# Kernel optimization log

Hardware: AMD Instinct MI355X
Metric: run time of the kernel (lower is better)

## Reference

```python
"""Two-layer interleaved hybrid decoder trunk (causal).

Layer 0: macaron half-step SwiGLU -> Griffin recurrent block (RG-LRU) -> macaron half-step SwiGLU.
Layer 1: macaron half-step SwiGLU -> LongNet-style mixture of dilated sliding-window attentions
         (QK-norm, shared T5 relative-position bias, groups merged by softmax denominators) -> half-step SwiGLU.
Input  x: (BATCH, SEQ, D_MODEL) float32.  Output: (BATCH, SEQ, D_MODEL).
"""
import math
import jax, jax.numpy as jnp
from jax import lax

D_MODEL = 1024
BATCH = 8
SEQ = 2048
DEPTH = 2

N_MIXERS = 2
N_A_LAYERS = (DEPTH + 1) // 2
N_B_LAYERS = DEPTH // 2
RMS_EPS = 1e-6

D_FF = 2816
FFN_RES = 0.5

D_RNN = 1280
N_RNN_BLOCKS = 10
RNN_BLOCK = D_RNN // N_RNN_BLOCKS
CONV_WIDTH = 4
LRU_C = 8.0

HEAD_DIM = 64
HEADS_PER_GROUP = D_MODEL // HEAD_DIM
DILATION_GROUPS = ((128, 1), (512, 4), (2048, 16))
N_GROUPS = len(DILATION_GROUPS)
N_ATT_HEADS = N_GROUPS * HEADS_PER_GROUP
QKV_WIDTH = 3 * N_ATT_HEADS * HEAD_DIM
ATT_OUT_WIDTH = HEADS_PER_GROUP * HEAD_DIM
N_BUCKETS = 32
MAX_DISTANCE = 2048


def rms_norm(x, g):
    xf = x.astype(jnp.float32)
    y = xf * lax.rsqrt(jnp.mean(xf * xf, axis=-1, keepdims=True) + RMS_EPS)
    return (y * g.astype(jnp.float32)).astype(x.dtype)


def swiglu(x, w_in, w_out):
    gate, up = jnp.split(x @ w_in, 2, axis=-1)
    return (jax.nn.silu(gate) * up) @ w_out


def rglru_mixer(x, w_in, conv_w, conv_b, w_a, b_a, w_x, b_x, lam, w_out):
    B, S, _ = x.shape
    gate, u = jnp.split(x @ w_in, 2, axis=-1)
    up = jnp.pad(u, ((0, 0), (CONV_WIDTH - 1, 0), (0, 0)))
    conv = conv_b
    for k in range(CONV_WIDTH):
        conv = conv + up[:, k:k + S] * conv_w[k]
    uf = conv.astype(jnp.float32)
    ub = uf.reshape(B, S, N_RNN_BLOCKS, RNN_BLOCK)
    r = jax.nn.sigmoid(jnp.einsum('bsnc,ncd->bsnd', ub, w_a.astype(jnp.float32)).reshape(B, S, D_RNN) + b_a.astype(jnp.float32))
    i = jax.nn.sigmoid(jnp.einsum('bsnc,ncd->bsnd', ub, w_x.astype(jnp.float32)).reshape(B, S, D_RNN) + b_x.astype(jnp.float32))
    log_a = -LRU_C * r * jax.nn.softplus(-lam.astype(jnp.float32))
    a = jnp.exp(log_a)
    b = jnp.sqrt(-jnp.expm1(2.0 * log_a)) * (i * uf)

    def combine(left, right):
        a1, b1 = left
        a2, b2 = right
        return a1 * a2, a2 * b1 + b2

    _, h = lax.associative_scan(combine, (a, b), axis=1)
    y = h.astype(x.dtype) * jax.nn.gelu(gate)
    return y @ w_out


def t5_causal_bucket(dist):
    max_exact = N_BUCKETS // 2
    n = jnp.maximum(dist, 0)
    nf = jnp.maximum(n, 1).astype(jnp.float32)
    large = max_exact + (jnp.log(nf / max_exact) / math.log(MAX_DISTANCE / max_exact) * (N_BUCKETS - max_exact)).astype(jnp.int32)
    large = jnp.minimum(large, N_BUCKETS - 1)
    return jnp.where(n < max_exact, n, large)


def dilated_group(q, k, v, bias_tbl, window, dilation):
    B, S, H, Dh = q.shape
    d = dilation
    blk = window // dilation
    span = d * blk
    Sp = ((S + span - 1) // span) * span
    pad = ((0, 0), (0, Sp - S), (0, 0), (0, 0))
    L = Sp // d
    nb = L // blk

    def to_sub(t):
        t = jnp.pad(t, pad).reshape(B, L, d, H, Dh).transpose(0, 2, 1, 3, 4)
        return t.reshape(B, d, nb, blk, H, Dh)

    def with_prev(t):
        prev = jnp.pad(t, ((0, 0), (0, 0), (1, 0), (0, 0), (0, 0), (0, 0)))[:, :, :-1]
        return jnp.concatenate([prev, t], axis=3)

    qs = to_sub(q).astype(jnp.float32)
    ks = with_prev(to_sub(k)).astype(jnp.float32)
    vs = with_prev(to_sub(v))
    scores = jnp.einsum('brnqhc,brnkhc->brnhqk', qs, ks) * (HEAD_DIM ** -0.5)

    qi = jnp.arange(blk)[:, None]
    kj = jnp.arange(2 * blk)[None, :]
    dist = qi - kj + blk
    band = (dist >= 0) & (dist <= blk)
    key_exists = (jnp.arange(nb)[:, None, None] > 0) | (kj[None] >= blk)
    mask = (band[None] & key_exists)[:, None]
    bias = bias_tbl.astype(jnp.float32)[t5_causal_bucket(dist * d)].transpose(2, 0, 1)
    scores = jnp.where(mask, scores + bias, -jnp.inf)
    lse = jax.nn.logsumexp(scores, axis=-1)
    p = jnp.exp(scores - lse[..., None])
    o = jnp.einsum('brnhqk,brnkhc->brnqhc', p, vs.astype(jnp.float32))
    o = o.reshape(B, d, L, H, Dh).transpose(0, 2, 1, 3, 4).reshape(B, Sp, H, Dh)[:, :S]
    lse = lse.transpose(0, 1, 2, 4, 3).reshape(B, d, L, H).transpose(0, 2, 1, 3).reshape(B, Sp, H)[:, :S]
    return o, lse


def dilated_attention(x, w_qkv, q_gain, k_gain, rel_bias, w_o):
    B, S, _ = x.shape
    qkv = (x @ w_qkv).reshape(B, S, 3, N_GROUPS, HEADS_PER_GROUP, HEAD_DIM)
    q = rms_norm(qkv[:, :, 0], q_gain)
    k = rms_norm(qkv[:, :, 1], k_gain)
    v = qkv[:, :, 2]
    outs, lses = [], []
    for g, (window, dilation) in enumerate(DILATION_GROUPS):
        tbl = rel_bias[:, g * HEADS_PER_GROUP:(g + 1) * HEADS_PER_GROUP]
        o, lse = dilated_group(q[:, :, g], k[:, :, g], v[:, :, g], tbl, window, dilation)
        outs.append(o)
        lses.append(lse)
    wts = jax.nn.softmax(jnp.stack(lses, axis=0), axis=0)
    o = jnp.einsum('gbsh,gbshc->bshc', wts, jnp.stack(outs, axis=0))
    return o.reshape(B, S, ATT_OUT_WIDTH).astype(x.dtype) @ w_o


def setup_inputs(seed: int = 0) -> dict:
    key = jax.random.key(seed)
    ks = jax.random.split(key, 24)
    nrm = jax.random.normal
    f32 = jnp.float32
    x = nrm(ks[0], (BATCH, SEQ, D_MODEL), f32)
    norm_g = 1.0 + 0.05 * nrm(ks[1], (DEPTH, 3, D_MODEL), f32)
    ffn_w_in = nrm(ks[2], (DEPTH, 2, D_MODEL, 2 * D_FF), f32) * D_MODEL ** -0.5
    ffn_w_out = nrm(ks[3], (DEPTH, 2, D_FF, D_MODEL), f32) * D_FF ** -0.5
    rnn_w_in = nrm(ks[4], (N_A_LAYERS, D_MODEL, 2 * D_RNN), f32) * D_MODEL ** -0.5
    rnn_conv_w = nrm(ks[5], (N_A_LAYERS, CONV_WIDTH, D_RNN), f32) * CONV_WIDTH ** -0.5
    rnn_conv_b = 0.02 * nrm(ks[6], (N_A_LAYERS, D_RNN), f32)
    rnn_w_a = nrm(ks[7], (N_A_LAYERS, N_RNN_BLOCKS, RNN_BLOCK, RNN_BLOCK), f32) * RNN_BLOCK ** -0.5
    rnn_b_a = 0.02 * nrm(ks[8], (N_A_LAYERS, D_RNN), f32)
    rnn_w_x = nrm(ks[9], (N_A_LAYERS, N_RNN_BLOCKS, RNN_BLOCK, RNN_BLOCK), f32) * RNN_BLOCK ** -0.5
    rnn_b_x = 0.02 * nrm(ks[10], (N_A_LAYERS, D_RNN), f32)
    a_c = jax.random.uniform(ks[11], (N_A_LAYERS, D_RNN), f32, 0.9, 0.999)
    a_base = a_c ** (1.0 / LRU_C)
    rnn_lambda = jnp.log(a_base) - jnp.log1p(-a_base)
    rnn_w_out = nrm(ks[12], (N_A_LAYERS, D_RNN, D_MODEL), f32) * D_RNN ** -0.5
    att_w_qkv = nrm(ks[13], (N_B_LAYERS, D_MODEL, QKV_WIDTH), f32) * D_MODEL ** -0.5
    att_q_gain = 1.0 + 0.05 * nrm(ks[14], (N_B_LAYERS, HEAD_DIM), f32)
    att_k_gain = 1.0 + 0.05 * nrm(ks[15], (N_B_LAYERS, HEAD_DIM), f32)
    att_w_o = nrm(ks[16], (N_B_LAYERS, ATT_OUT_WIDTH, D_MODEL), f32) * ATT_OUT_WIDTH ** -0.5
    rel_bias = 0.5 * nrm(ks[17], (N_BUCKETS, N_ATT_HEADS), f32)
    return {'x': x, 'norm_g': norm_g, 'ffn_w_in': ffn_w_in, 'ffn_w_out': ffn_w_out,
            'rnn_w_in': rnn_w_in, 'rnn_conv_w': rnn_conv_w, 'rnn_conv_b': rnn_conv_b,
            'rnn_w_a': rnn_w_a, 'rnn_b_a': rnn_b_a, 'rnn_w_x': rnn_w_x, 'rnn_b_x': rnn_b_x,
            'rnn_lambda': rnn_lambda, 'rnn_w_out': rnn_w_out,
            'att_w_qkv': att_w_qkv, 'att_q_gain': att_q_gain, 'att_k_gain': att_k_gain,
            'att_w_o': att_w_o, 'rel_bias': rel_bias}


def reference(x, norm_g, ffn_w_in, ffn_w_out, rnn_w_in, rnn_conv_w, rnn_conv_b,
              rnn_w_a, rnn_b_a, rnn_w_x, rnn_b_x, rnn_lambda, rnn_w_out,
              att_w_qkv, att_q_gain, att_k_gain, att_w_o, rel_bias):
    for layer in range(DEPTH):
        g = norm_g[layer]
        x = x + FFN_RES * swiglu(rms_norm(x, g[0]), ffn_w_in[layer, 0], ffn_w_out[layer, 0])
        h = rms_norm(x, g[1])
        j = layer // N_MIXERS
        if layer % N_MIXERS == 0:
            x = x + rglru_mixer(h, rnn_w_in[j], rnn_conv_w[j], rnn_conv_b[j], rnn_w_a[j], rnn_b_a[j],
                                rnn_w_x[j], rnn_b_x[j], rnn_lambda[j], rnn_w_out[j])
        else:
            x = x + dilated_attention(h, att_w_qkv[j], att_q_gain[j], att_k_gain[j], rel_bias, att_w_o[j])
        x = x + FFN_RES * swiglu(rms_norm(x, g[2]), ffn_w_in[layer, 1], ffn_w_out[layer, 1])
    return x
```

## Files before the change

kernel.hip:

```cpp
#include <hip/hip_runtime.h>
#include <cstdio>
#include <cstdint>

#ifndef SINGLE_LAUNCH
#define SINGLE_LAUNCH 1
#endif

namespace pg8 {
#define PG8_LAS __attribute__((address_space(3)))
typedef unsigned short bf16_t;
typedef short bf16x8 __attribute__((ext_vector_type(8)));
typedef float f32x4 __attribute__((ext_vector_type(4)));
typedef unsigned u32x4 __attribute__((ext_vector_type(4)));
constexpr int BM = 256, BK = 64, HALF = 128, HTB = HALF * BK * 2, STAGE_BYTES = 8 * HTB, NXCD = 8, WGM = 8;

__host__ __device__ __forceinline__ int lds_byte(int r, int c) { return (r >> 3) * 1024 + (r & 7) * 128 + ((((c >> 3) ^ (r & 7)) & 7) << 4) + (c & 7) * 2; }
__host__ __device__ __forceinline__ void stage_rc(int b, int& R, int& C) { const int sidx = b / 1024, w = b % 1024, rowin = w / 128, pch = (w % 128) / 16; R = sidx * 8 + rowin; C = ((pch ^ rowin) & 7) * 8; }
__host__ __device__ __forceinline__ int perm32(int rho) { const int n = rho >> 4, i = rho & 15; return 8 * (i >> 2) + 4 * n + (i & 3); }

struct Unit { int pm, pn; };
struct Gemm { const bf16_t* A; const bf16_t* Bt; int M, N, K; };

struct StaticOrder {
    int nM, nN, nwg, G, c;
    __host__ __device__ void init(int M, int N, int G_, int c_) { nM = M / BM; nN = N / BM; nwg = nM * nN; G = G_; c = c_; }
    __host__ __device__ bool next(int i, Unit& u) const {
        const long L = (long)i * G + c; if (L >= nwg) return false;
        int wgid = (int)L; { const int q = nwg / NXCD, r = nwg % NXCD, xcd = wgid % NXCD, off = wgid / NXCD; wgid = (xcd < r ? xcd * (q + 1) : r * (q + 1) + (xcd - r) * q) + off; }
        const int nig = WGM * nN, gid = wgid / nig, fm = gid * WGM, gsz = (nM - fm) < WGM ? (nM - fm) : WGM;
        u.pm = fm + ((wgid % nig) % gsz); u.pn = (wgid % nig) / gsz; return true;
    }
    __device__ __forceinline__ void a_ready(const Unit&) const {}
    __device__ __forceinline__ void done(const Unit&) const {}
};

__device__ __forceinline__ unsigned cvt_pk_bf16(float lo, float hi) { unsigned r; asm volatile("v_cvt_pk_bf16_f32 %0, %1, %2" : "=v"(r) : "v"(lo), "v"(hi)); return r; }

__device__ __forceinline__ int fresh_lane() { int l; asm volatile("v_mbcnt_lo_u32_b32 %0, -1, 0\n\tv_mbcnt_hi_u32_b32 %0, -1, %0" : "=v"(l)); return l; }
template <class Epi, class Sched, bool ALIGN_EPI = false, bool SP2 = false>
__device__ __forceinline__ void gemm_phase(PG8_LAS unsigned char* lds, const Gemm g, const Sched& S, const Epi& E, const int wave_) {
    int tid_ = wave_ * 64 + fresh_lane();
    const int tid = tid_, wid = wave_, lane = tid & 63, wr = wid >> 2, wc = wid & 3, fr = lane & 15, fq = lane >> 4;
    const int K = g.K, nt = K / BK;
    unsigned voffA, voffB;
    { int R, C; stage_rc(tid * 16, R, C); const int Rb = Epi::PERM ? ((R & ~31) + perm32(R & 31)) : R; voffA = (unsigned)(R * K + C) * 2u; voffB = (unsigned)(Rb * K + C) * 2u; }
    const size_t pstep = (size_t)64 * K * 2;
    const size_t kstep = (size_t)(BK * 2);
    const size_t hstep = (size_t)HALF * K * 2;
    const size_t tstep = 2 * hstep;
    const unsigned ldsw = (unsigned)wid * 1024u;
    const int aoff = lds_byte(wr * 64 + fr, fq * 8), boff = lds_byte(wc * 32 + fr, fq * 8);
#define PG8_SA(b, h) (((b) * 2 + (h)) * HTB)
#define PG8_SB(b, h) ((4 + (b) * 2 + (h)) * HTB)
#define PG8_STAGE(bufoff, gbase, voff) do { _Pragma("unroll") for (int _i = 0; _i < 2; ++_i) \
        __builtin_amdgcn_global_load_lds((const unsigned*)((const char*)(gbase) + _i * pstep + (voff)), (PG8_LAS unsigned*)(lds + (bufoff) + ldsw + _i * 8192), 16, 0, 0); } while (0)
#define PG8_LDA(dst, b, h) do { _Pragma("unroll") for (int m = 0; m < 4; ++m) _Pragma("unroll") for (int k = 0; k < 2; ++k) dst[m][k] = *(const PG8_LAS bf16x8*)(lds + PG8_SA(b, h) + (aoff ^ (k * 64)) + m * 2048); } while (0)
#define PG8_LDB(dst, b, h) do { _Pragma("unroll") for (int n = 0; n < 2; ++n) _Pragma("unroll") for (int k = 0; k < 2; ++k) dst[n][k] = *(const PG8_LAS bf16x8*)(lds + PG8_SB(b, h) + (boff ^ (k * 64)) + n * 2048); } while (0)
#define PG8_MMA(ai, bj, At, Bt) do { __builtin_amdgcn_s_setprio(1); _Pragma("unroll") for (int m = 0; m < 4; ++m) _Pragma("unroll") for (int n = 0; n < 2; ++n) _Pragma("unroll") for (int k = 0; k < 2; ++k) \
        acc[ai][bj][m][n] = __builtin_amdgcn_mfma_f32_16x16x32_bf16(Bt[n][k], At[m][k], acc[ai][bj][m][n], 0, 0, 0); __builtin_amdgcn_s_setprio(0); } while (0)
#define PG8_WAIT_V(n) asm volatile("s_waitcnt vmcnt(" #n ")" ::: "memory")
#define PG8_WAIT_L(n) asm volatile("s_waitcnt lgkmcnt(" #n ")" ::: "memory")
#define PG8_BAR __builtin_amdgcn_s_barrier()
#define PG8_SCHED __builtin_amdgcn_sched_barrier(0)
    Unit cur, nxt; int ui = 0;
    if (!S.next(0, cur)) return;
    f32x4 acc[2][2][4][2];
#pragma unroll
    for (int a = 0; a < 2; ++a)
#pragma unroll
        for (int b = 0; b < 2; ++b)
#pragma unroll
            for (int m = 0; m < 4; ++m)
#pragma unroll
                for (int n = 0; n < 2; ++n) acc[a][b][m][n] = (f32x4){0.f, 0.f, 0.f, 0.f};
    bf16x8 At[4][2], B0[2][2], B1[2][2];
    const char* cA = (const char*)g.A + (size_t)cur.pm * tstep; const char* cB = (const char*)g.Bt + (size_t)cur.pn * tstep;
    S.a_ready(cur);
    if constexpr (SP2) {
        PG8_STAGE(PG8_SB(0, 0), cB, voffB); PG8_STAGE(PG8_SB(0, 1), cB + hstep, voffB); PG8_STAGE(PG8_SA(0, 0), cA, voffA); PG8_STAGE(PG8_SA(0, 1), cA + hstep, voffA);
        if (wr == 1) PG8_BAR;
        PG8_WAIT_V(2); PG8_BAR;
        PG8_STAGE(PG8_SB(1, 0), cB + kstep, voffB); PG8_STAGE(PG8_SA(1, 0), cA + kstep, voffA); PG8_STAGE(PG8_SB(1, 1), cB + hstep + kstep, voffB);
        PG8_WAIT_V(6); PG8_BAR;
    } else {
        PG8_STAGE(PG8_SB(0, 0), cB, voffB); PG8_STAGE(PG8_SA(0, 0), cA, voffA); PG8_STAGE(PG8_SB(0, 1), cB + hstep, voffB); PG8_STAGE(PG8_SA(0, 1), cA + hstep, voffA);
        if (wr == 1) PG8_BAR;
        PG8_WAIT_V(4); PG8_BAR;
        PG8_STAGE(PG8_SB(1, 0), cB + kstep, voffB); PG8_STAGE(PG8_SA(1, 0), cA + kstep, voffA); PG8_STAGE(PG8_SB(1, 1), cB + hstep + kstep, voffB);
        PG8_WAIT_V(6); PG8_BAR;
    }
    for (;;) {
        const bool has_next = S.next(ui + 1, nxt);
        const char* nA = has_next ? (const char*)g.A + (size_t)nxt.pm * tstep : cA; const char* nB = has_next ? (const char*)g.Bt + (size_t)nxt.pn * tstep : cB;
        for (int t = 0; t < nt; t += 2) {
            const bool last = (t == nt - 2);
            const char* a1 = cA + (size_t)(t + 1) * kstep;
            const char* a2 = last ? nA : cA + (size_t)(t + 2) * kstep; const char* b2 = last ? nB : cB + (size_t)(t + 2) * kstep;
            const char* a3 = a2 + kstep; const char* b3 = b2 + kstep;
            if (last && has_next) S.a_ready(nxt);
            if constexpr (SP2) {
            PG8_LDB(B0, 0, 0); PG8_LDB(B1, 0, 1); PG8_SCHED; PG8_LDA(At, 0, 0); PG8_STAGE(PG8_SA(1, 1), a1 + hstep, voffA);
            PG8_WAIT_V(8); PG8_WAIT_L(0); PG8_BAR; PG8_MMA(0, 0, At, B0); PG8_MMA(0, 1, At, B1); PG8_BAR; PG8_SCHED;
            PG8_LDA(At, 0, 1); PG8_STAGE(PG8_SB(0, 0), b2, voffB); PG8_STAGE(PG8_SB(0, 1), b2 + hstep, voffB); PG8_STAGE(PG8_SA(0, 0), a2, voffA);
            PG8_WAIT_V(8); PG8_WAIT_L(0); PG8_BAR; PG8_MMA(1, 0, At, B0); PG8_MMA(1, 1, At, B1); PG8_BAR; PG8_SCHED;
            PG8_LDB(B0, 1, 0); PG8_LDB(B1, 1, 1); PG8_SCHED; PG8_LDA(At, 1, 0); PG8_STAGE(PG8_SA(0, 1), a2 + hstep, voffA);
            PG8_WAIT_V(8); PG8_WAIT_L(0); PG8_BAR; PG8_MMA(0, 0, At, B0); PG8_MMA(0, 1, At, B1); PG8_BAR; PG8_SCHED;
            PG8_LDA(At, 1, 1); PG8_STAGE(PG8_SB(1, 0), b3, voffB); PG8_STAGE(PG8_SB(1, 1), b3 + hstep, voffB); PG8_STAGE(PG8_SA(1, 0), a3, voffA);
            PG8_WAIT_V(8); PG8_WAIT_L(0); PG8_BAR; PG8_MMA(1, 0, At, B0); PG8_MMA(1, 1, At, B1); PG8_BAR; PG8_SCHED;
            } else {
            PG8_LDB(B0, 0, 0); PG8_SCHED; PG8_LDA(At, 0, 0); PG8_STAGE(PG8_SA(1, 1), a1 + hstep, voffA);
            PG8_WAIT_L(8); PG8_BAR; PG8_WAIT_L(0); PG8_MMA(0, 0, At, B0); PG8_BAR; PG8_SCHED;
            PG8_LDB(B1, 0, 1); PG8_STAGE(PG8_SB(0, 0), b2, voffB);
            PG8_BAR; PG8_WAIT_L(0); PG8_MMA(0, 1, At, B1); PG8_BAR;
            PG8_LDA(At, 0, 1); PG8_STAGE(PG8_SA(0, 0), a2, voffA);
            PG8_BAR; PG8_WAIT_L(0); PG8_MMA(1, 0, At, B0); PG8_BAR; PG8_SCHED;
            PG8_STAGE(PG8_SB(0, 1), b2 + hstep, voffB);
            PG8_WAIT_V(6); PG8_BAR; PG8_MMA(1, 1, At, B1); PG8_BAR;
            PG8_LDB(B0, 1, 0); PG8_SCHED; PG8_LDA(At, 1, 0); PG8_STAGE(PG8_SA(0, 1), a2 + hstep, voffA);
            PG8_WAIT_L(8); PG8_BAR; PG8_WAIT_L(0); PG8_MMA(0, 0, At, B0); PG8_BAR; PG8_SCHED;
            PG8_LDB(B1, 1, 1); PG8_STAGE(PG8_SB(1, 0), b3, voffB);
            PG8_BAR; PG8_WAIT_L(0); PG8_MMA(0, 1, At, B1); PG8_BAR;
            PG8_LDA(At, 1, 1); PG8_STAGE(PG8_SA(1, 0), a3, voffA);
            PG8_BAR; PG8_WAIT_L(0); PG8_MMA(1, 0, At, B0); PG8_BAR; PG8_SCHED;
            PG8_STAGE(PG8_SB(1, 1), b3 + hstep, voffB);
            PG8_WAIT_V(6); PG8_BAR; PG8_MMA(1, 1, At, B1); PG8_BAR;
            }
        }
        if constexpr (ALIGN_EPI) { if (wr == 0) PG8_BAR; }
        E(acc, cur, ui, wr, wc, fr, fq); S.done(cur);
        if (!has_next) break;
#pragma unroll
        for (int a = 0; a < 2; ++a)
#pragma unroll
            for (int b = 0; b < 2; ++b)
#pragma unroll
                for (int m = 0; m < 4; ++m)
#pragma unroll
                    for (int n = 0; n < 2; ++n) acc[a][b][m][n] = (f32x4){0.f, 0.f, 0.f, 0.f};
        cur = nxt; cA = nA; cB = nB; ++ui;
        if constexpr (ALIGN_EPI) { if (wr == 1) PG8_BAR; }
    }
    PG8_WAIT_V(0);
    if constexpr (!ALIGN_EPI) { if (wr == 0) PG8_BAR; }
    PG8_BAR;
#undef PG8_SA
#undef PG8_SB
#undef PG8_STAGE
#undef PG8_LDA
#undef PG8_LDB
#undef PG8_MMA
#undef PG8_WAIT_V
#undef PG8_WAIT_L
#undef PG8_BAR
#undef PG8_SCHED
}
}

constexpr int BATCH = 8, SEQ = 2048, D = 1024, M = BATCH * SEQ;
constexpr int FF = 2816, DRNN = 1280, NBLK = 10, RBLK = 128, CONVW = 4;
constexpr int NHEAD = 16, HD = 64, NGRP = 3, NQKV = 9216;
constexpr float RMS_EPS = 1e-6f;
constexpr float LOG2E = 1.4426950408889634f;
constexpr int NWAVES = 8;

typedef unsigned short bf16;
typedef unsigned v4u __attribute__((ext_vector_type(4)));
typedef unsigned v2u __attribute__((ext_vector_type(2)));
typedef float f32x4 __attribute__((ext_vector_type(4)));
#define GAS __attribute__((address_space(1)))
#define LAS __attribute__((address_space(3)))
typedef GAS unsigned gu32;
#define RLX_AGENT __ATOMIC_RELAXED, __HIP_MEMORY_SCOPE_AGENT
#define LDS_WAIT() asm volatile("s_waitcnt lgkmcnt(0)" ::: "memory")

#ifndef RESID_BF16
#define RESID_BF16 1
#endif
constexpr size_t MiB = 1u << 20;
constexpr size_t WS_CTL = 0, CTL_ZERO_BYTES = 1 * MiB;
constexpr size_t WS_SSQ = 1 * MiB;
constexpr size_t WS_BIAS = 2 * MiB;
constexpr size_t WS_XB = 3 * MiB;
constexpr size_t WS_WO = 35 * MiB;
constexpr size_t WS_WQKV = 37 * MiB;
constexpr size_t WS_QKV = 55 * MiB;
constexpr size_t QKV_SLAB = (size_t)M * 1024 * 2;
constexpr size_t WS_TAIL = 343 * MiB;
constexpr size_t WS_END = 349 * MiB;
constexpr size_t WS_WIN0 = 55 * MiB, WS_WOUT0 = 66 * MiB, WS_WIN1 = 72 * MiB, WS_WOUT1 = 83 * MiB, WS_WIN2 = 89 * MiB, WS_WOUT2 = 100 * MiB;
constexpr size_t WS_WRIN = 106 * MiB, WS_WROUT = 111 * MiB, WS_WA = 114 * MiB, WS_WX = 114 * MiB + 512 * 1024;
constexpr size_t WS_ACT = 115 * MiB;
constexpr size_t WS_G = 203 * MiB, WS_U = 243 * MiB, WS_Y = 283 * MiB;
constexpr size_t WS_ATT = WS_QKV + 3 * QKV_SLAB;
constexpr size_t WS_WOUT3 = WS_TAIL;
constexpr size_t WS_ACT3 = WS_QKV;
static_assert(WS_Y + (size_t)M * DRNN * 2 <= WS_TAIL && WS_ACT + (size_t)M * FF * 2 <= WS_G && WS_WX + 327680 <= WS_ACT, "ws map");
static_assert(WS_QKV + 9 * QKV_SLAB == WS_TAIL && WS_WOUT3 + (size_t)D * FF * 2 <= WS_END && RESID_BF16 == 1, "ws map");
constexpr int CW_BAR = 4096;

constexpr int RING_BYTES = 131072;
constexpr int RSTD_OFF = RING_BYTES + 1024, RSTD_MAX_UNITS = 9, GAIN_OFF = RSTD_OFF + RSTD_MAX_UNITS * 256 * 4;
constexpr int LDS_BYTES = 147456;
constexpr int MISC_OFF = LDS_BYTES - 128;
static_assert(GAIN_OFF + 512 <= LDS_BYTES - 128, "LDS map");

#define XB_TMO      128
#define XB_XCNT(j)  (256  + 64 * (j))
#define XB_XSUB(j)  (1280 + 64 * (j))
#define XB_XGEN(j)  (2304 + 64 * (j))
#define XB_TOP      3328
#define XB_TOPGEN   3392
#define XCD_BAR_WORDS 3456
#define XB_SPIN_CAP (1u << 18)
__device__ __forceinline__ unsigned xb_ld(unsigned* p)              { return __hip_atomic_load(p, __ATOMIC_RELAXED, __HIP_MEMORY_SCOPE_AGENT); }
__device__ __forceinline__ unsigned xb_add(unsigned* p, unsigned v) { return __hip_atomic_fetch_add(p, v, __ATOMIC_RELAXED, __HIP_MEMORY_SCOPE_AGENT); }
__device__ __forceinline__ unsigned xb_xcc_id() { return (unsigned)__builtin_amdgcn_s_getreg((3 << 11) | 20) & 0xFu; }
#define XB_SPIN(cond, bar) do { unsigned _sp = 0; while (cond) { __builtin_amdgcn_s_sleep(1); \
    if ((++_sp & 255u) == 0u) { if (xb_ld(&(bar)[XB_TMO])) break; if (_sp > XB_SPIN_CAP) { atomicAdd(&(bar)[XB_TMO], 1u); break; } } } } while (0)
struct XcdBarrier { unsigned* bar; unsigned x; volatile LAS unsigned* st; };
__device__ __forceinline__ XcdBarrier xcd_barrier_post(unsigned* bar, volatile LAS unsigned* st, const int tid) {
    XcdBarrier b; b.bar = bar; b.x = xb_xcc_id(); b.st = st;
    if (tid == 0) (void)xb_add(&bar[XB_XCNT(b.x)], 1u);
    return b;
}
__device__ __forceinline__ void xcd_barrier_complete(unsigned* bar, unsigned x, unsigned& nloc, unsigned& nx) {
    const unsigned G = gridDim.x * gridDim.y * gridDim.z;
    unsigned sum, cnt, mine, sp = 0u;
    for (;;) {
        sum = 0u; cnt = 0u; mine = 0u;
#pragma unroll
        for (unsigned j = 0; j < 16; ++j) { const unsigned c = xb_ld(&bar[XB_XCNT(j)]); sum += c; cnt += (c > 0u) ? 1u : 0u; mine = (j == x) ? c : mine; }
        if (sum == G) break;
        __builtin_amdgcn_s_sleep(1);
        if ((++sp & 255u) == 0u) { if (xb_ld(&bar[XB_TMO])) break; if (sp > XB_SPIN_CAP) { atomicAdd(&bar[XB_TMO], 1u); break; } }
    }
    nloc = mine > 0u ? mine : 1u; nx = cnt > 0u ? cnt : 1u;
}
__device__ __forceinline__ void xcd_barrier(const XcdBarrier& b, const int tid) {
    asm volatile("s_waitcnt vmcnt(0)" ::: "memory");
    __syncthreads();
    if (tid == 0) {
        unsigned* bar = b.bar;
        __builtin_amdgcn_s_waitcnt(0);
        unsigned nloc = b.st[0], nx = b.st[1];
        if (nloc == 0u) { xcd_barrier_complete(bar, b.x, nloc, nx); b.st[0] = nloc; b.st[1] = nx; }
        const unsigned old = xb_add(&bar[XB_XSUB(b.x)], 1u);
        const unsigned gen = old / nloc;
        if (old + 1u == (gen + 1u) * nloc) {
            __builtin_amdgcn_fence(__ATOMIC_RELEASE, "agent");
            asm volatile("s_waitcnt vmcnt(0)" ::: "memory");
            const unsigned og = xb_add(&bar[XB_TOP], 1u);
            const unsigned tg = og / nx;
            if (og + 1u == (tg + 1u) * nx) xb_add(&bar[XB_TOPGEN], 1u);
            else XB_SPIN(xb_ld(&bar[XB_TOPGEN]) == tg, bar);
            __builtin_amdgcn_fence(__ATOMIC_ACQUIRE, "agent");
            xb_add(&bar[XB_XGEN(b.x)], 1u);
            asm volatile("s_waitcnt vmcnt(0)" ::: "memory");
        } else {
            XB_SPIN(xb_ld(&bar[XB_XGEN(b.x)]) == gen, bar);
            __builtin_amdgcn_fence(__ATOMIC_ACQUIRE, "agent");
            asm volatile("s_waitcnt vmcnt(0)" ::: "memory");
        }
    }
    __syncthreads();
}

__device__ __forceinline__ unsigned f2bf(float f) { unsigned u = __builtin_bit_cast(unsigned, f); return (u + 0x7fffu + ((u >> 16) & 1u)) >> 16; }
__device__ __forceinline__ unsigned pk2(float lo, float hi) { return f2bf(lo) | (f2bf(hi) << 16); }
__device__ __forceinline__ float bf_lo(unsigned w) { return __builtin_bit_cast(float, w << 16); }
__device__ __forceinline__ float bf_hi(unsigned w) { return __builtin_bit_cast(float, w & 0xffff0000u); }
__device__ __forceinline__ float bf2f(bf16 v) { return __builtin_bit_cast(float, (unsigned)v << 16); }
__device__ __forceinline__ float wave_sum(float v) {
#pragma unroll
    for (int o = 1; o < 64; o <<= 1) v += __shfl_xor(v, o);
    return v;
}
__device__ __forceinline__ float fast_sigmoid(float x) { return __builtin_amdgcn_rcpf(1.f + __builtin_amdgcn_exp2f(-LOG2E * x)); }
__device__ __forceinline__ float row_rstd(const float* ssq, int row) {
    const f32x4* p = (const f32x4*)(ssq + (size_t)row * 16); const f32x4 a = p[0], b = p[1], c = p[2], d = p[3];
    const float s = ((a.x + a.y) + (a.z + a.w)) + ((b.x + b.y) + (b.z + b.w)) + ((c.x + c.y) + (c.z + c.w)) + ((d.x + d.y) + (d.z + d.w));
    return rsqrtf(s * (1.0f / D) + RMS_EPS);
}

typedef float f32x2 __attribute__((ext_vector_type(2)));
template <class Sched> __device__ __forceinline__ void fill_rstd(LAS unsigned char* lds, const Sched& S, const float* ssq, int tid) {
    LAS float* rt = (LAS float*)(lds + RSTD_OFF); pg8::Unit u;
    for (int i = 0; i < RSTD_MAX_UNITS && S.next(i, u); ++i)
        if ((tid >> 8) == (i & 1)) { const int r = tid & 255; rt[i * 256 + r] = row_rstd(ssq, u.pm * 256 + r); }
    __syncthreads();
}
using pg8::Unit;
__device__ __forceinline__ f32x2 silu_mul_pk(f32x2 g, f32x2 up) {
    const f32x2 t = g * (-LOG2E); f32x2 e; e.x = __builtin_amdgcn_exp2f(t.x); e.y = __builtin_amdgcn_exp2f(t.y);
    const f32x2 d = e + 1.0f; f32x2 r; r.x = __builtin_amdgcn_rcpf(d.x); r.y = __builtin_amdgcn_rcpf(d.y);
    return (g * r) * up;
}
struct EpiSwiGLU {
    static constexpr bool PERM = true;
    const LAS float* rtab; bf16* act;
    __device__ __forceinline__ void operator()(const f32x4 (&acc)[2][2][4][2], const Unit& u, int ui, int wr, int wc, int fr, int fq) const {
#pragma unroll
        for (int ai = 0; ai < 2; ++ai)
#pragma unroll
            for (int m = 0; m < 4; ++m) {
                const int rl = ai * 128 + wr * 64 + m * 16 + fr, row = u.pm * 256 + rl;
                const float rs = rtab[ui * 256 + rl];
                f32x2 v[4];
#pragma unroll
                for (int n = 0; n < 2; ++n)
#pragma unroll
                    for (int e = 0; e < 2; ++e) { const f32x2 g = (f32x2){acc[ai][0][m][n][2 * e], acc[ai][0][m][n][2 * e + 1]} * rs, up = (f32x2){acc[ai][1][m][n][2 * e], acc[ai][1][m][n][2 * e + 1]} * rs;
                        v[n * 2 + e] = silu_mul_pk(g, up); }
                v4u w; w.x = pg8::cvt_pk_bf16(v[0].x, v[0].y); w.y = pg8::cvt_pk_bf16(v[1].x, v[1].y); w.z = pg8::cvt_pk_bf16(v[2].x, v[2].y); w.w = pg8::cvt_pk_bf16(v[3].x, v[3].y);
                *(v4u*)(act + (size_t)row * FF + u.pn * 128 + wc * 32 + 8 * fq) = w;
            }
    }
};
#ifndef RESID_BF16
#define RESID_BF16 1
#endif
struct EpiRes {
    static constexpr bool PERM = true;
    const float* xin; float* xout; bf16* xb; float* ssq; float scale;
    __device__ __forceinline__ void operator()(const f32x4 (&acc)[2][2][4][2], const Unit& u, int ui, int wr, int wc, int fr, int fq) const {
        if (xin) run<true>(acc, u, wr, wc, fr, fq); else run<false>(acc, u, wr, wc, fr, fq);
    }
    template <bool F32IN> __device__ __forceinline__ void run(const f32x4 (&acc)[2][2][4][2], const Unit& u, int wr, int wc, int fr, int fq) const {
#pragma unroll
        for (int ai = 0; ai < 2; ++ai) {
            f32x4 xv[4][2][2];
#pragma unroll
            for (int m = 0; m < 4; ++m)
#pragma unroll
                for (int bj = 0; bj < 2; ++bj) { const size_t off = (size_t)(u.pm * 256 + ai * 128 + wr * 64 + m * 16 + fr) * D + u.pn * 256 + bj * 128 + wc * 32 + 8 * fq;
                    if (F32IN) { xv[m][bj][0] = *(const f32x4*)(xin + off); xv[m][bj][1] = *(const f32x4*)(xin + off + 4); }
                    else { const v4u w = *(const v4u*)(xb + off); xv[m][bj][0] = (f32x4){bf_lo(w.x), bf_hi(w.x), bf_lo(w.y), bf_hi(w.y)}; xv[m][bj][1] = (f32x4){bf_lo(w.z), bf_hi(w.z), bf_lo(w.w), bf_hi(w.w)}; } }
#pragma unroll
            for (int m = 0; m < 4; ++m) {
                const int row = u.pm * 256 + ai * 128 + wr * 64 + m * 16 + fr;
                float ss = 0.f;
#pragma unroll
                for (int bj = 0; bj < 2; ++bj) {
                    const size_t off = (size_t)row * D + u.pn * 256 + bj * 128 + wc * 32 + 8 * fq;
                    const f32x4 y0 = xv[m][bj][0] + acc[ai][bj][m][0] * scale, y1 = xv[m][bj][1] + acc[ai][bj][m][1] * scale;
                    if (xout) { *(f32x4*)(xout + off) = y0; *(f32x4*)(xout + off + 4) = y1; }
                    v4u w; w.x = pg8::cvt_pk_bf16(y0[0], y0[1]); w.y = pg8::cvt_pk_bf16(y0[2], y0[3]); w.z = pg8::cvt_pk_bf16(y1[0], y1[1]); w.w = pg8::cvt_pk_bf16(y1[2], y1[3]);
                    *(v4u*)(xb + off) = w;
                    ss += (y0[0] * y0[0] + y0[1] * y0[1]) + (y0[2] * y0[2] + y0[3] * y0[3]) + (y1[0] * y1[0] + y1[1] * y1[1]) + (y1[2] * y1[2] + y1[3] * y1[3]);
                }
                ss += __shfl_xor(ss, 16); ss += __shfl_xor(ss, 32);
                if (fq == 0) ssq[(size_t)row * 16 + u.pn * 4 + wc] = ss;
            }
            asm volatile("" ::: "memory");
        }
    }
};
struct EpiRnnIn {
    static constexpr bool PERM = true;
    const LAS float* rtab; bf16* Gb; bf16* Ub;
    template <bool GATE> __device__ __forceinline__ void run(const f32x4 (&acc)[2][2][4][2], const Unit& u, int ui, int wr, int wc, int fr, int fq, bf16* dstb, int pc) const {
#pragma unroll
        for (int ai = 0; ai < 2; ++ai)
#pragma unroll
            for (int m = 0; m < 4; ++m) {
                const int rl = ai * 128 + wr * 64 + m * 16 + fr, row = u.pm * 256 + rl;
                const float rs = rtab[ui * 256 + rl];
#pragma unroll
                for (int bj = 0; bj < 2; ++bj) {
                    f32x2 v[4];
#pragma unroll
                    for (int n = 0; n < 2; ++n)
#pragma unroll
                        for (int e = 0; e < 2; ++e) { f32x2 x = (f32x2){acc[ai][bj][m][n][2 * e], acc[ai][bj][m][n][2 * e + 1]} * rs;
                            if (GATE) {
                                const f32x2 t = (x * x * 0.044715f + 1.0f) * x * (-1.5957691216057308f * LOG2E); f32x2 ex; ex.x = __builtin_amdgcn_exp2f(t.x); ex.y = __builtin_amdgcn_exp2f(t.y);
                                const f32x2 d = ex + 1.0f; f32x2 r; r.x = __builtin_amdgcn_rcpf(d.x); r.y = __builtin_amdgcn_rcpf(d.y); x = x * r; }
                            v[n * 2 + e] = x; }
                    v4u w; w.x = pg8::cvt_pk_bf16(v[0].x, v[0].y); w.y = pg8::cvt_pk_bf16(v[1].x, v[1].y); w.z = pg8::cvt_pk_bf16(v[2].x, v[2].y); w.w = pg8::cvt_pk_bf16(v[3].x, v[3].y);
                    *(v4u*)(dstb + (size_t)row * DRNN + pc * 256 + bj * 128 + wc * 32 + 8 * fq) = w;
                }
            }
    }
    __device__ __forceinline__ void operator()(const f32x4 (&acc)[2][2][4][2], const Unit& u, int ui, int wr, int wc, int fr, int fq) const {
        if (u.pn < 5) run<true>(acc, u, ui, wr, wc, fr, fq, Gb, u.pn); else run<false>(acc, u, ui, wr, wc, fr, fq, Ub, u.pn - 5);
    }
};
struct EpiQKV {
    static constexpr bool PERM = true;
    const LAS float* rtab; const LAS float* gtab; bf16* qkv;
    __device__ __forceinline__ void operator()(const f32x4 (&acc)[2][2][4][2], const Unit& u, int ui, int wr, int wc, int fr, int fq) const {
        const int hs = u.pn * 4 + wc, kind = hs / 48, gh = hs - kind * 48, g = gh >> 4, h = gh & 15, l2d = 2 * g;
        bf16* slab = qkv + (size_t)(kind * 3 + g) * ((size_t)M * 1024);
        f32x4 gv[2][2];
#pragma unroll
        for (int bj = 0; bj < 2; ++bj)
#pragma unroll
            for (int n = 0; n < 2; ++n) { gv[bj][n] = (f32x4){1.f, 1.f, 1.f, 1.f}; if (kind < 2) gv[bj][n] = *(const LAS f32x4*)(gtab + kind * 64 + 32 * bj + 8 * fq + 4 * n); }
#pragma unroll
        for (int ai = 0; ai < 2; ++ai)
#pragma unroll
            for (int m = 0; m < 4; ++m) {
                const int rl = ai * 128 + wr * 64 + m * 16 + fr, row = u.pm * 256 + rl;
                const float rs = rtab[ui * 256 + rl];
                f32x4 v[2][2]; float ss = 0.f;
#pragma unroll
                for (int bj = 0; bj < 2; ++bj)
#pragma unroll
                    for (int n = 0; n < 2; ++n) { v[bj][n] = acc[ai][bj][m][n] * rs; const f32x4 t = v[bj][n] * v[bj][n]; ss += (t[0] + t[1]) + (t[2] + t[3]); }
                float rn = 1.f;
                if (kind < 2) { ss += __shfl_xor(ss, 16); ss += __shfl_xor(ss, 32); rn = rsqrtf(ss * (1.0f / HD) + RMS_EPS); }
                const int b = row >> 11, t = row & 2047, rres = t & ((1 << l2d) - 1), l = t >> l2d, L = 2048 >> l2d;
                bf16* dst = slab + ((size_t)(b * 16 + h) * 2048 + rres * L + l) * 64 + 8 * fq;
#pragma unroll
                for (int bj = 0; bj < 2; ++bj) {
                    const f32x4 a0 = v[bj][0] * gv[bj][0] * rn, a1 = v[bj][1] * gv[bj][1] * rn;
                    v4u w; w.x = pg8::cvt_pk_bf16(a0[0], a0[1]); w.y = pg8::cvt_pk_bf16(a0[2], a0[3]); w.z = pg8::cvt_pk_bf16(a1[0], a1[1]); w.w = pg8::cvt_pk_bf16(a1[2], a1[3]);
                    *(v4u*)(dst + 32 * bj) = w;
                }
            }
    }
};

struct Args { const float* in[18]; float* out; unsigned char* ws; int ph_lo, ph_hi; };
enum { I_X = 0, I_NORMG, I_FFN_WIN, I_FFN_WOUT, I_RNN_WIN, I_CONV_W, I_CONV_B, I_WA, I_BA, I_WX, I_BX, I_LAM, I_RNN_WOUT, I_WQKV, I_QGAIN, I_KGAIN, I_WO, I_RELB };

struct Ctx { LAS unsigned char* lds; int tid, lane, wave, G, vcu; unsigned char* ws; };

typedef short v4i16_t __attribute__((ext_vector_type(4)));
__device__ __forceinline__ v4i16_t vtr16(const LAS unsigned char* p) { return __builtin_amdgcn_ds_read_tr16_b64_v4i16((LAS v4i16_t*)p); }
enum { CM_NONE = 0, CM_FFN = 1, CM_QKV = 2 };
__device__ __forceinline__ int colmap(int mode, int vr) {
    if (mode == CM_FFN) { const int pn = vr >> 8, w = vr & 255; return (w >> 7) * FF + 128 * pn + (w & 127); }
    if (mode == CM_QKV) { const int pn = vr >> 8, w = vr & 255, bj = w >> 7, wc = (w >> 5) & 3, j = w & 31; return 256 * pn + 64 * wc + 32 * bj + j; }
    return vr;
}
__device__ __forceinline__ void transpose_item(const float* W, int K, int N, const float* gvec, bf16* WT, int mode, LAS unsigned char* scr, int item, int lane) {
    const int nblk = N / 64, kb = item / nblk, nb = item - kb * nblk, k0 = 64 * kb, vr0 = 64 * nb;
    const int col4 = lane & 15, rsub = lane >> 4, nsrc = colmap(mode, vr0 + 32 * (col4 >> 3)) + (col4 & 7) * 4;
    const float* src = W + (size_t)(k0 + rsub) * N + nsrc;
    f32x4 w[16];
#pragma unroll
    for (int i = 0; i < 16; ++i) w[i] = __builtin_nontemporal_load((const GAS f32x4*)(src + (size_t)(4 * i) * N));
    if (gvec) {
#pragma unroll
        for (int i = 0; i < 16; ++i) w[i] = w[i] * gvec[k0 + 4 * i + rsub];
    }
#pragma unroll
    for (int i = 0; i < 16; ++i) { v2u p; p.x = pg8::cvt_pk_bf16(w[i][0], w[i][1]); p.y = pg8::cvt_pk_bf16(w[i][2], w[i][3]);
        *(LAS v2u*)(scr + (col4 >> 3) * 4096 + (4 * i + rsub) * 64 + (col4 & 7) * 8) = p; }
    const int q = (lane & 15) >> 2, p4 = lane & 3, gidx = lane >> 4;
#pragma unroll
    for (int r = 0; r < 8; ++r) { const int nb16 = r >> 1, kh = r & 1, kbase = 32 * kh + 8 * gidx;
        const LAS unsigned char* a = scr + (nb16 >> 1) * 4096 + (kbase + q) * 64 + ((nb16 & 1) * 16 + 4 * p4) * 2;
        const v4i16_t lo = vtr16(a), hi = vtr16(a + 4 * 64);
        v4u o; { const v2u l2 = __builtin_bit_cast(v2u, lo), h2 = __builtin_bit_cast(v2u, hi); o.x = l2.x; o.y = l2.y; o.z = h2.x; o.w = h2.y; }
        *(GAS v4u*)(WT + (size_t)(vr0 + nb16 * 16 + (lane & 15)) * K + k0 + kbase) = o; }
}
struct MatJob { const float* W; int K, N; const float* g; bf16* WT; int mode; };
__device__ __forceinline__ MatJob mat_job(const Ctx& C, const Args& a, int idx) {
    unsigned char* ws = C.ws; const float* ng = a.in[I_NORMG]; MatJob j;
    switch (idx) {
    case 0: j = MatJob{a.in[I_FFN_WIN] + (size_t)0 * D * 2 * FF, D, 2 * FF, ng + 0 * D, (bf16*)(ws + WS_WIN0), CM_FFN}; break;
    case 1: j = MatJob{a.in[I_FFN_WOUT] + (size_t)0 * FF * D, FF, D, nullptr, (bf16*)(ws + WS_WOUT0), CM_NONE}; break;
    case 2: j = MatJob{a.in[I_RNN_WIN], D, 2 * DRNN, ng + 1 * D, (bf16*)(ws + WS_WRIN), CM_NONE}; break;
    case 3: j = MatJob{a.in[I_RNN_WOUT], DRNN, D, nullptr, (bf16*)(ws + WS_WROUT), CM_NONE}; break;
    case 4: j = MatJob{a.in[I_FFN_WIN] + (size_t)1 * D * 2 * FF, D, 2 * FF, ng + 2 * D, (bf16*)(ws + WS_WIN1), CM_FFN}; break;
    case 5: j = MatJob{a.in[I_FFN_WOUT] + (size_t)1 * FF * D, FF, D, nullptr, (bf16*)(ws + WS_WOUT1), CM_NONE}; break;
    case 6: j = MatJob{a.in[I_WO], D, D, nullptr, (bf16*)(ws + WS_WO), CM_NONE}; break;
    case 7: j = MatJob{a.in[I_WQKV], D, NQKV, ng + 4 * D, (bf16*)(ws + WS_WQKV), CM_QKV}; break;
    case 8: j = MatJob{a.in[I_FFN_WIN] + (size_t)2 * D * 2 * FF, D, 2 * FF, ng + 3 * D, (bf16*)(ws + WS_WIN2), CM_FFN}; break;
    case 9: j = MatJob{a.in[I_FFN_WOUT] + (size_t)2 * FF * D, FF, D, nullptr, (bf16*)(ws + WS_WOUT2), CM_NONE}; break;
    case 10: j = MatJob{a.in[I_FFN_WIN] + (size_t)3 * D * 2 * FF, D, 2 * FF, ng + 5 * D, (bf16*)a.out, CM_FFN}; break;
    default: j = MatJob{a.in[I_FFN_WOUT] + (size_t)3 * FF * D, FF, D, nullptr, (bf16*)(ws + WS_WOUT3), CM_NONE}; break;
    }
    return j;
}
__device__ __forceinline__ void convert_mats(const Ctx& C, const Args& a, int first, int last, int gw, int NGW) {
    LAS unsigned char* scr = C.lds + C.wave * 8192;
    int base = 0;
    for (int mi = first; mi < last; ++mi) {
        const MatJob j = mat_job(C, a, mi); const int cnt = (j.K / 64) * (j.N / 64);
        int it = (gw - base) % NGW; if (it < 0) it += NGW;
        for (; it < cnt; it += NGW) transpose_item(j.W, j.K, j.N, j.g, j.WT, j.mode, scr, it, C.lane);
        base += cnt;
    }
}
__device__ __forceinline__ void spare_convert(const Ctx& C, const Args& a, int first, int last, int nwg) {
    const int R = (nwg + C.G - 1) / C.G, first_spare = nwg - (R - 1) * C.G, nspare = C.G - first_spare, c = (int)blockIdx.x;
    if (nspare > 0) { if (c >= first_spare) convert_mats(C, a, first, last, (c - first_spare) * NWAVES + C.wave, nspare * NWAVES); }
    else convert_mats(C, a, first, last, c * NWAVES + C.wave, C.G * NWAVES);
    __syncthreads();
}
__device__ __forceinline__ int t5_bucket(int n) {
    if (n < 16) return n;
    int b = 16;
    b += (n >= 22) + (n >= 30) + (n >= 40) + (n >= 54) + (n >= 73) + (n >= 99) + (n >= 134) + (n >= 182) + (n >= 246) + (n >= 332) + (n >= 450) + (n >= 609) + (n >= 825) + (n >= 1117) + (n >= 1513);
    return b;
}
__device__ __forceinline__ void p_prologue(const Ctx& C, const Args& a) {
    const int gw = C.vcu * NWAVES + C.wave, NGW = C.G * NWAVES;
    convert_mats(C, a, 0, 1, gw, NGW);
    {   LAS unsigned char* scr = C.lds + C.wave * 8192;
        for (int it = gw; it < 2 * NBLK * 4; it += NGW) { const int which = it / (NBLK * 4), r = it % (NBLK * 4), blk = r >> 2, sub = r & 3;
            const float* W = (which ? a.in[I_WX] : a.in[I_WA]) + (size_t)blk * RBLK * RBLK; bf16* WT = (bf16*)(C.ws + (which ? WS_WX : WS_WA)) + (size_t)blk * RBLK * RBLK;
            transpose_item(W, RBLK, RBLK, nullptr, WT, CM_NONE, scr, sub, C.lane); } }
    const float* x = a.in[I_X]; bf16* xb = (bf16*)(C.ws + WS_XB); float* ssq = (float*)(C.ws + WS_SSQ);
    for (int m = gw; m < M; m += NGW) {
        const GAS f32x4* xr = (const GAS f32x4*)(x + (size_t)m * D) + C.lane; f32x4 v[4]; float s = 0.f;
#pragma unroll
        for (int j = 0; j < 4; ++j) { v[j] = __builtin_nontemporal_load(xr + 64 * j); s += (v[j].x * v[j].x + v[j].y * v[j].y) + (v[j].z * v[j].z + v[j].w * v[j].w); }
        s = wave_sum(s);
        GAS v2u* o8 = (GAS v2u*)(xb + (size_t)m * D) + C.lane;
#pragma unroll
        for (int j = 0; j < 4; ++j) { v2u w; w.x = pk2(v[j].x, v[j].y); w.y = pk2(v[j].z, v[j].w); o8[64 * j] = w; }
        if (C.lane < 16) ssq[(size_t)m * 16 + C.lane] = (C.lane == 0) ? s : 0.f;
    }
    float* bt = (float*)(C.ws + WS_BIAS); const float* rb = a.in[I_RELB];
    for (int i = blockIdx.x * 512 + C.tid; i < 48 * 129; i += C.G * 512) { const int gh = i / 129, dist = i - gh * 129, g = gh >> 4;
        bt[gh * 132 + dist] = rb[t5_bucket(dist << (2 * g)) * 48 + gh] * LOG2E; }
}

typedef float f32x16 __attribute__((ext_vector_type(16)));
typedef short bf16x8v __attribute__((ext_vector_type(8)));
constexpr int RM_WB = 0, RM_WB_GATE = 64 * 272, RM_CW = 36864, RM_CMP = RM_CW + 2560, RM_TILE = 49152, RM_TILE_BYTES = 36 * 256, RM_END = RM_TILE + 8 * RM_TILE_BYTES;
static_assert(RM_WB + 2 * RM_WB_GATE <= RM_CW && RM_CMP + 2 * 2 * 8 * 64 * 4 <= RM_TILE && RM_END <= RING_BYTES, "rnn-mid LDS map");
__device__ __forceinline__ bf16x8v pack8(const float (&v)[8]) {
    v4u w; w.x = pg8::cvt_pk_bf16(v[0], v[1]); w.y = pg8::cvt_pk_bf16(v[2], v[3]); w.z = pg8::cvt_pk_bf16(v[4], v[5]); w.w = pg8::cvt_pk_bf16(v[6], v[7]);
    return __builtin_bit_cast(bf16x8v, w);
}
__device__ __forceinline__ void p_rnn_mid(const Ctx& C, const Args& a) {
    const bf16* U = (const bf16*)(C.ws + WS_U); const bf16* Gb = (const bf16*)(C.ws + WS_G); bf16* Y = (bf16*)(C.ws + WS_Y);
    const bf16* WAb = (const bf16*)(C.ws + WS_WA); const bf16* WXb = (const bf16*)(C.ws + WS_WX);
    LAS unsigned char* L = C.lds;
    LAS float* CW = (LAS float*)(L + RM_CW); LAS float* CMP = (LAS float*)(L + RM_CMP);
    const int wave = C.wave;
    LAS unsigned char* wt = L + RM_TILE + wave * RM_TILE_BYTES;
    for (int item = blockIdx.x; item < BATCH * NBLK * 2; item += C.G) {
        const int b = item / (NBLK * 2), n = (item % (NBLK * 2)) >> 1, half = item & 1;
        int tid = C.tid; asm volatile("" : "+v"(tid));
        const int lane = tid & 63, r32 = lane & 31, hh = lane >> 5;
        __syncthreads();
#pragma unroll
        for (int p = 0; p < 4; ++p) { const int idx = p * 512 + tid, gate = idx >> 10, rem = idx & 1023, row = rem >> 4, c16 = rem & 15;
            const v4u w = *(const v4u*)((gate ? WXb : WAb) + (size_t)(n * 128 + 64 * half + row) * 128 + c16 * 8);
            *(LAS v4u*)(L + RM_WB + gate * RM_WB_GATE + row * 272 + c16 * 16) = w; }
        CW[tid] = a.in[I_CONV_W][(tid >> 7) * DRNN + n * 128 + (tid & 127)];
        if (tid < 128) CW[512 + tid] = a.in[I_CONV_B][n * 128 + tid];
        __syncthreads();
        float ba[2], bx[2], spl[2], Ht[2];
#pragma unroll
        for (int cb = 0; cb < 2; ++cb) { const int ch = n * 128 + 64 * half + 32 * cb + r32; ba[cb] = a.in[I_BA][ch]; bx[cb] = a.in[I_BX][ch];
            spl[cb] = -8.0f * LOG2E * log1pf(expf(-a.in[I_LAM][ch])); Ht[cb] = 0.f; }
        bf16x8v idf[2];
#pragma unroll
        for (int sp = 0; sp < 2; ++sp)
#pragma unroll
            for (int j = 0; j < 8; ++j) idf[sp][j] = (16 * sp + 8 * hh + j == r32) ? (short)0x3F80 : (short)0;
        const int urow = lane >> 4, uch = lane & 15, grow = lane >> 3, gch = lane & 7;
        v4u uraw[9], graw[4];
#define RM_LOADU(TILE) do { const int tp_ = (TILE) * 256 + wave * 32; const int ub_ = (b * SEQ + tp_ - 3 + urow) * DRNN + n * 128 + uch * 8;        \
        _Pragma("unroll") for (int i_ = 0; i_ < 9; ++i_) uraw[i_] = *(const v4u*)(U + (ptrdiff_t)(ub_ + i_ * 4 * DRNN)); \
        if (tp_ == 0 && urow < 3) uraw[0] = (v4u){0u, 0u, 0u, 0u};         } while (0)
#define RM_LOADG(TILE) do { const int gb_ = (b * SEQ + (TILE) * 256 + wave * 32 + grow) * DRNN + n * 128 + 64 * half + gch * 8; \
        _Pragma("unroll") for (int i_ = 0; i_ < 4; ++i_) graw[i_] = *(const v4u*)(Gb + (unsigned)(gb_ + i_ * 8 * DRNN)); } while (0)
        RM_LOADU(0);
        for (int tile = 0; tile < 8; ++tile) {
            const int tposw = tile * 256 + wave * 32;
            const size_t tok0 = (size_t)b * SEQ + tposw;
            LAS float* CWt = CW; LAS unsigned char* WBt = L + RM_WB; asm volatile("" : "+v"(CWt), "+v"(WBt));
            RM_LOADG(tile);
#pragma unroll
            for (int i = 0; i < 9; ++i) { const int rl = 4 * i + urow; *(LAS v4u*)(wt + rl * 256 + ((uch ^ (rl & 15)) << 4)) = uraw[i]; }
            {
                const int tg = lane >> 4, cc = lane & 15;
                f32x2 wv[4][4], bv2[4];
#pragma unroll
                for (int k = 0; k < 4; ++k) { const f32x4 w0 = *(const LAS f32x4*)(CWt + k * 128 + 8 * cc), w1 = *(const LAS f32x4*)(CWt + k * 128 + 8 * cc + 4);
                    wv[k][0] = (f32x2){w0[0], w0[1]}; wv[k][1] = (f32x2){w0[2], w0[3]}; wv[k][2] = (f32x2){w1[0], w1[1]}; wv[k][3] = (f32x2){w1[2], w1[3]}; }
                { const f32x4 b0 = *(const LAS f32x4*)(CWt + 512 + 8 * cc), b1 = *(const LAS f32x4*)(CWt + 512 + 8 * cc + 4);
                  bv2[0] = (f32x2){b0[0], b0[1]}; bv2[1] = (f32x2){b0[2], b0[3]}; bv2[2] = (f32x2){b1[0], b1[1]}; bv2[3] = (f32x2){b1[2], b1[3]}; }
                v4u ur[11];
#pragma unroll
                for (int j = 0; j < 11; ++j) { const int rl = 8 * tg + j; ur[j] = *(const LAS v4u*)(wt + rl * 256 + ((cc ^ (rl & 15)) << 4)); }
                f32x2 o[8][4];
#pragma unroll
                for (int i = 0; i < 8; ++i)
#pragma unroll
                    for (int e = 0; e < 4; ++e) o[i][e] = bv2[e];
#pragma unroll
                for (int j = 0; j < 11; ++j) {
                    const f32x2 u0 = (f32x2){bf_lo(ur[j].x), bf_hi(ur[j].x)}, u1 = (f32x2){bf_lo(ur[j].y), bf_hi(ur[j].y)}, u2 = (f32x2){bf_lo(ur[j].z), bf_hi(ur[j].z)}, u3 = (f32x2){bf_lo(ur[j].w), bf_hi(ur[j].w)};
#pragma unroll
                    for (int k = 0; k < 4; ++k) { const int i = j - k; if (i >= 0 && i < 8) {
                        o[i][0] += wv[k][0] * u0; o[i][1] += wv[k][1] * u1; o[i][2] += wv[k][2] * u2; o[i][3] += wv[k][3] * u3; } }
                }
#pragma unroll
                for (int i = 0; i < 8; ++i) { const int rl = 8 * tg + i;
                    v4u w; w.x = pg8::cvt_pk_bf16(o[i][0].x, o[i][0].y); w.y = pg8::cvt_pk_bf16(o[i][1].x, o[i][1].y); w.z = pg8::cvt_pk_bf16(o[i][2].x, o[i][2].y); w.w = pg8::cvt_pk_bf16(o[i][3].x, o[i][3].y);
                    *(LAS v4u*)(wt + rl * 256 + ((cc ^ (rl & 15)) << 4)) = w; }
            }
            bf16x8v af[8];
#pragma unroll
            for (int s = 0; s < 8; ++s) af[s] = *(const LAS bf16x8v*)(wt + r32 * 256 + (((2 * s + hh) ^ (r32 & 15)) << 4));
#pragma unroll
            for (int i = 0; i < 4; ++i) *(LAS v4u*)(wt + (8 * i + grow) * 128 + gch * 16) = graw[i];
            f32x16 acc[2][2], ufa[2];
#pragma unroll
            for (int cb = 0; cb < 2; ++cb)
#pragma unroll
                for (int e = 0; e < 16; ++e) { acc[0][cb][e] = 0.f; acc[1][cb][e] = 0.f; ufa[cb][e] = 0.f; }
            bf16x8v bq[2][4];
#define RM_LDB(S, DST) do { _Pragma("unroll") for (int g_ = 0; g_ < 2; ++g_) _Pragma("unroll") for (int c_ = 0; c_ < 2; ++c_) \
                DST[g_ * 2 + c_] = *(const LAS bf16x8v*)(WBt + g_ * RM_WB_GATE + (32 * c_ + r32) * 272 + (16 * (S) + 8 * hh) * 2); } while (0)
            RM_LDB(0, bq[0]);
#pragma unroll
            for (int s = 0; s < 8; ++s) {
                if (s < 7) RM_LDB(s + 1, bq[(s + 1) & 1]);
#pragma unroll
                for (int gt = 0; gt < 2; ++gt)
#pragma unroll
                    for (int cb = 0; cb < 2; ++cb) acc[gt][cb] = __builtin_amdgcn_mfma_f32_32x32x16_bf16(af[s], bq[s & 1][gt * 2 + cb], acc[gt][cb], 0, 0, 0);
            }
#undef RM_LDB
#pragma unroll
            for (int cb = 0; cb < 2; ++cb)
#pragma unroll
                for (int sp = 0; sp < 2; ++sp) { const bf16x8v asel = half ? af[4 + 2 * cb + sp] : af[2 * cb + sp];
                    ufa[cb] = __builtin_amdgcn_mfma_f32_32x32x16_bf16(asel, idf[sp], ufa[cb], 0, 0, 0); }
#pragma unroll
            for (int cb = 0; cb < 2; ++cb)
#pragma unroll
                for (int e = 0; e < 16; ++e) {
                    const float uf = ufa[cb][e];
                    const float r = fast_sigmoid(acc[0][cb][e] + ba[cb]), ii = fast_sigmoid(acc[1][cb][e] + bx[cb]);
                    const float av = __builtin_amdgcn_exp2f(r * spl[cb]);
                    const float bv = __builtin_amdgcn_sqrtf(fmaxf(1.f - av * av, 0.f)) * (ii * uf);
                    acc[0][cb][e] = av; acc[1][cb][e] = bv;
                }
            float A0[2][4], B0[2][4], A1[2][4], B1[2][4];
            const int par = tile & 1;
#pragma unroll
            for (int cb = 0; cb < 2; ++cb) {
                float Aw = 1.f, Bw = 0.f;
#pragma unroll
                for (int q = 0; q < 4; ++q) {
                    const float a0 = acc[0][cb][4 * q], a1 = acc[0][cb][4 * q + 1], a2 = acc[0][cb][4 * q + 2], a3 = acc[0][cb][4 * q + 3];
                    const float Ag = (a0 * a1) * (a2 * a3);
                    const float Bg = ((acc[1][cb][4 * q] * a1 + acc[1][cb][4 * q + 1]) * a2 + acc[1][cb][4 * q + 2]) * a3 + acc[1][cb][4 * q + 3];
                    const float pA = __shfl_xor(Ag, 32), pB = __shfl_xor(Bg, 32);
                    A0[cb][q] = hh ? pA : Ag; B0[cb][q] = hh ? pB : Bg; A1[cb][q] = hh ? Ag : pA; B1[cb][q] = hh ? Bg : pB;
                    Bw = Bw * A0[cb][q] + B0[cb][q]; Aw *= A0[cb][q]; Bw = Bw * A1[cb][q] + B1[cb][q]; Aw *= A1[cb][q];
                }
                if (hh == 0) { CMP[((par * 2 + 0) * 8 + wave) * 64 + 32 * cb + r32] = Aw; CMP[((par * 2 + 1) * 8 + wave) * 64 + 32 * cb + r32] = Bw; }
            }
            __syncthreads();
            if (tile < 7) RM_LOADU(tile + 1);
#pragma unroll
            for (int cb = 0; cb < 2; ++cb) {
                float h = Ht[cb], hin = 0.f;
#pragma unroll
                for (int v = 0; v < 8; ++v) { const float Av = CMP[((par * 2 + 0) * 8 + v) * 64 + 32 * cb + r32], Bv = CMP[((par * 2 + 1) * 8 + v) * 64 + 32 * cb + r32];
                    hin = (v == wave) ? h : hin; h = Av * h + Bv; }
                Ht[cb] = h;
                float hc = hin;
#pragma unroll
                for (int q = 0; q < 4; ++q) {
                    const float c0 = hc; hc = A0[cb][q] * hc + B0[cb][q]; const float c1 = hc; hc = A1[cb][q] * hc + B1[cb][q];
                    float hv = hh ? c1 : c0;
#pragma unroll
                    for (int i = 0; i < 4; ++i) { const int e = 4 * q + i; hv = acc[0][cb][e] * hv + acc[1][cb][e];
                        const int tl = (e & 3) + 8 * (e >> 2) + 4 * hh;
                        LAS bf16* gp = (LAS bf16*)(wt + tl * 128 + (32 * cb + r32) * 2);
                        *gp = (bf16)f2bf(hv * bf2f(*gp)); }
                }
            }
#pragma unroll
            for (int i = 0; i < 4; ++i) { const v4u w = *(const LAS v4u*)(wt + (8 * i + grow) * 128 + gch * 16);
                *(v4u*)(Y + (unsigned)(((int)tok0 + 8 * i + grow) * DRNN + n * 128 + 64 * half + gch * 8)) = w; }
        }
#undef RM_LOADU
#undef RM_LOADG
    }
    const int nitems = BATCH * NBLK * 2;
    if (C.G > nitems) { if ((int)blockIdx.x >= nitems) convert_mats(C, a, 4, 7, ((int)blockIdx.x - nitems) * NWAVES + wave, (C.G - nitems) * NWAVES); }
    else { __syncthreads(); convert_mats(C, a, 4, 7, (int)blockIdx.x * NWAVES + wave, C.G * NWAVES); }
}
struct AttnUnit { const bf16* qrows; const bf16* kres; const bf16* vres; int l0, kb_lo, eoff; };
__device__ __forceinline__ AttnUnit attn_unit(const bf16* QKV, int g, int bh, int llin0, bool dbl) {
    AttnUnit u; const size_t SLAB = (size_t)M * 1024; const int L = SEQ >> (2 * g);
    u.l0 = llin0 & (L - 1); { const int lo_ = u.l0 - (dbl ? 160 : 128); u.kb_lo = lo_ > 0 ? lo_ : 0; } u.eoff = g * 192;
    u.qrows = QKV + (size_t)g * SLAB + ((size_t)bh * SEQ + llin0) * HD;
    u.kres = u.qrows + 3 * SLAB - (size_t)u.l0 * HD; u.vres = u.qrows + 6 * SLAB - (size_t)u.l0 * HD;
    return u;
}
typedef __bf16 bf16x2n __attribute__((ext_vector_type(2)));
__device__ __forceinline__ unsigned cvtpk_n(float lo, float hi) { const f32x2 v = {lo, hi}; return __builtin_bit_cast(unsigned, __builtin_convertvector(v, bf16x2n)); }
__device__ __forceinline__ float xhalf_max(float x) { float a = x, b = x; asm("s_nop 1\n\tv_permlane32_swap_b32 %0, %1\n\tv_max_f32 %0, %0, %1" : "+v"(a), "+v"(b)); return a; }
__device__ __forceinline__ float xhalf_sum(float x) { float a = x, b = x; asm("s_nop 1\n\tv_permlane32_swap_b32 %0, %1\n\tv_add_f32 %0, %0, %1" : "+v"(a), "+v"(b)); return a; }
constexpr int AT_VT = 0, AT_EXT = 8 * 8192, AT_LACC = AT_EXT + 4 * 592 * 4, AT_OACC = AT_LACC + 2048;
static_assert(AT_LACC + 512 * 4 <= AT_OACC && AT_OACC + 512 * 128 <= MISC_OFF, "attention LDS map");
#define AT_QBLOCK(QF, O0, O1, MROW, LSUM, EB) do { \
        const LAS f32x4* bp_ = (const LAS f32x4*)(ext + (EB)); \
        const f32x4 bq_[4] = {bp_[0], bp_[-2], bp_[-4], bp_[-6]};               \
        f32x16 p_; _Pragma("unroll") for (int e = 0; e < 16; ++e) p_[e] = 0.f; \
        _Pragma("unroll") for (int s_ = 0; s_ < 4; ++s_) p_ = __builtin_amdgcn_mfma_f32_32x32x16_bf16(kf[s_], QF[s_], p_, 0, 0, 0); \
        float bm_ = -1e30f; \
        _Pragma("unroll") for (int e = 0; e < 16; ++e) { p_[e] += bq_[e >> 2][3 - (e & 3)]; bm_ = fmaxf(bm_, p_[e]); } \
        bm_ = xhalf_max(bm_); \
        const float mn_ = fmaxf(MROW, bm_), alpha_ = __builtin_amdgcn_exp2f(MROW - mn_); MROW = mn_; \
        float ps_ = 0.f; \
        _Pragma("unroll") for (int e = 0; e < 16; ++e) { p_[e] = __builtin_amdgcn_exp2f(p_[e] - mn_); ps_ += p_[e]; } \
        LSUM = LSUM * alpha_ + ps_; \
        _Pragma("unroll") for (int e = 0; e < 16; ++e) { O0[e] *= alpha_; O1[e] *= alpha_; } \
        _Pragma("unroll") for (int s_ = 0; s_ < 2; ++s_) { \
            v4u w_; w_.x = cvtpk_n(p_[8 * s_], p_[8 * s_ + 1]); w_.y = cvtpk_n(p_[8 * s_ + 2], p_[8 * s_ + 3]); w_.z = cvtpk_n(p_[8 * s_ + 4], p_[8 * s_ + 5]); w_.w = cvtpk_n(p_[8 * s_ + 6], p_[8 * s_ + 7]); \
            const bf16x8v pf_ = __builtin_bit_cast(bf16x8v, w_); \
            const v4i16_t a00_ = vtr16(vt + (16 * s_) * 64 + vtr_off), a01_ = vtr16(vt + (16 * s_ + 8) * 64 + vtr_off), a10_ = vtr16(vt + 2048 + (16 * s_) * 64 + vtr_off), a11_ = vtr16(vt + 2048 + (16 * s_ + 8) * 64 + vtr_off); \
            O0 = __builtin_amdgcn_mfma_f32_32x32x16_bf16((bf16x8v){a00_[0], a00_[1], a00_[2], a00_[3], a01_[0], a01_[1], a01_[2], a01_[3]}, pf_, O0, 0, 0, 0); \
            O1 = __builtin_amdgcn_mfma_f32_32x32x16_bf16((bf16x8v){a10_[0], a10_[1], a10_[2], a10_[3], a11_[0], a11_[1], a11_[2], a11_[3]}, pf_, O1, 0, 0, 0); } \
    } while (0)
#define AT_COMBINE(MODE, O0, O1, MROW, LSUM, TL) do { \
        const float ltot_ = xhalf_sum(LSUM), inv_ = 1.f / ltot_, lse_ = MROW + log2f(ltot_); const int tl_ = (TL); \
        LAS unsigned char* orow_ = C.lds + AT_OACC + tl_ * 128; LAS float* lacc_ = (LAS float*)(C.lds + AT_LACC); \
        float wo_ = 0.f, wn_ = inv_; \
        if (MODE != 0) { const float lo_ = lacc_[tl_], mx_ = fmaxf(lo_, lse_), eo_ = __builtin_amdgcn_exp2f(lo_ - mx_), en_ = __builtin_amdgcn_exp2f(lse_ - mx_), rs_ = 1.f / (eo_ + en_); \
            wo_ = eo_ * rs_; wn_ = en_ * rs_ * inv_; if (MODE == 1 && hh == 0) lacc_[tl_] = mx_ + log2f(eo_ + en_); } \
        else if (hh == 0) lacc_[tl_] = lse_; \
        _Pragma("unroll") for (int q = 0; q < 4; ++q) { \
            LAS v2u* p0_ = (LAS v2u*)(orow_ + ((q ^ (tl_ & 7)) << 4) + 8 * hh); LAS v2u* p1_ = (LAS v2u*)(orow_ + (((4 + q) ^ (tl_ & 7)) << 4) + 8 * hh); \
            float a_[8] = {O0[4 * q] * wn_, O0[4 * q + 1] * wn_, O0[4 * q + 2] * wn_, O0[4 * q + 3] * wn_, O1[4 * q] * wn_, O1[4 * q + 1] * wn_, O1[4 * q + 2] * wn_, O1[4 * q + 3] * wn_}; \
            if (MODE != 0) { const v2u c0_ = *p0_, c1_ = *p1_; \
                a_[0] += wo_ * bf_lo(c0_.x); a_[1] += wo_ * bf_hi(c0_.x); a_[2] += wo_ * bf_lo(c0_.y); a_[3] += wo_ * bf_hi(c0_.y); \
                a_[4] += wo_ * bf_lo(c1_.x); a_[5] += wo_ * bf_hi(c1_.x); a_[6] += wo_ * bf_lo(c1_.y); a_[7] += wo_ * bf_hi(c1_.y); } \
            v2u w0_, w1_; w0_.x = cvtpk_n(a_[0], a_[1]); w0_.y = cvtpk_n(a_[2], a_[3]); w1_.x = cvtpk_n(a_[4], a_[5]); w1_.y = cvtpk_n(a_[6], a_[7]); \
            if (MODE != 2) { *p0_ = w0_; *p1_ = w1_; } \
            else { bf16* g_ = ATT + (size_t)(row0 + tl_) * 1024 + h * 64 + 8 * q + 4 * hh; *(v2u*)g_ = w0_; *(v2u*)(g_ + 32) = w1_; } } \
    } while (0)
__device__ __forceinline__ void p_attn(const Ctx& C, bf16* ATT) {
    const bf16* QKV = (const bf16*)(C.ws + WS_QKV); const float* bt = (const float*)(C.ws + WS_BIAS);
    LAS float* ext = (LAS float*)(C.lds + AT_EXT);
    LAS unsigned char* vt = C.lds + AT_VT + C.wave * 8192; LAS unsigned char* kt = vt + 4096;
    const int wave = C.wave;
    v4u kfn[4], vvn[4];
#define AT_LOADKV(U, KB) do { const bf16* kblk_ = (U).kres + (size_t)(KB) * HD; const bf16* vblk_ = (U).vres + (size_t)(KB) * HD; \
        _Pragma("unroll") for (int i_ = 0; i_ < 4; ++i_) { vvn[i_] = *(const v4u*)(vblk_ + (8 * i_ + crow8) * HD + cch * 8); kfn[i_] = *(const v4u*)(kblk_ + (8 * i_ + crow8) * HD + cch * 8); } } while (0)
#define AT_TILE2FRAG(RAW, OFS, FR) do { _Pragma("unroll") for (int i_ = 0; i_ < 4; ++i_) *(LAS v4u*)(kt + (8 * i_ + crow8) * 128 + ((cch ^ crow8) << 4)) = RAW[(OFS) + i_]; \
        _Pragma("unroll") for (int s_ = 0; s_ < 4; ++s_) FR[s_] = *(const LAS bf16x8v*)(kt + r32 * 128 + (((2 * s_ + hh) ^ (r32 & 7)) << 4)); } while (0)
#define AT_LOADQFRAG(U, ROW0, FR) do { v4u q_[4]; _Pragma("unroll") for (int i_ = 0; i_ < 4; ++i_) q_[i_] = *(const v4u*)((U).qrows + ((ROW0) + 8 * i_ + crow8) * HD + cch * 8); AT_TILE2FRAG(q_, 0, FR); } while (0)
#define AT_STEP(KB) do { const int kb_ = (KB); \
            bf16x8v kf[4]; \
            if (dbl && kb_ == cu.l0 - 32) AT_TILE2FRAG(qraw, 0, qfY);            \
            _Pragma("unroll") for (int i = 0; i < 4; ++i) *(LAS v4u*)(vt + (cch >> 2) * 2048 + (8 * i + crow8) * 64 + (cch & 3) * 16) = vvn[i]; \
            AT_TILE2FRAG(kfn, 0, kf); \
            {   const bool instep_ = (kb_ - 32 >= cu.kb_lo);                     \
                const bf16* kblk_ = instep_ ? cu.kres + (size_t)(kb_ - 32) * HD : nu.kres + (size_t)nu.l0 * HD; const bf16* vblk_ = instep_ ? cu.vres + (size_t)(kb_ - 32) * HD : nu.vres + (size_t)nu.l0 * HD; \
                _Pragma("unroll") for (int i_ = 0; i_ < 4; ++i_) { vvn[i_] = *(const v4u*)(vblk_ + (8 * i_ + crow8) * HD + cch * 8); kfn[i_] = *(const v4u*)(kblk_ + (8 * i_ + crow8) * HD + cch * 8); } \
                if (!instep_) AT_LOADQ(nu, 0); else if (dbl && kb_ == cu.l0) AT_LOADQ(cu, -32); } \
            const int ebX = cu.eoff + cu.l0 + r32 - kb_ - 4 * hh + 32 - 3 + 591 * ((r32 + 1) & 3);     \
            if (kb_ >= cu.l0 - 128) { AT_QBLOCK(qfX, oX0, oX1, mX, lX, ebX); } \
            if (dbl && kb_ < cu.l0) { AT_QBLOCK(qfY, oY0, oY1, mY, lY, ebX - 32); } \
        } while (0)
#define AT_ZERO(O0, O1, MR, LS) do { _Pragma("unroll") for (int e = 0; e < 16; ++e) { O0[e] = 0.f; O1[e] = 0.f; } MR = -1e30f; LS = 0.f; } while (0)
#define AT_DESC(V, STEP, U) do { const int v_ = (V), st_ = (STEP), bh_ = (v_ >> 1) & 127, sx_ = ((v_ & 1) << 1) | (v_ >> 8), s_ = (sx_ == 0) ? 0 : (sx_ == 1) ? 3 : (sx_ == 2) ? 1 : 2, g_ = st_ < 2 ? st_ : 2, j_ = st_ < 2 ? 1 : st_ - 2; \
        const int ll_ = (g_ == 0) ? 512 * s_ + 64 * wave + 32 * j_ : (g_ == 1) ? (wave >> 1) * 512 + 128 * s_ + 64 * (wave & 1) + 32 * j_ : (2 * wave + j_) * 128 + 32 * s_; \
        U = attn_unit(QKV, g_, bh_, ll_, st_ < 2); } while (0)
#define AT_LOADQ(U, R0) do { _Pragma("unroll") for (int i_ = 0; i_ < 4; ++i_) qraw[i_] = *(const v4u*)((U).qrows + ((R0) + 8 * i_ + crow8) * HD + cch * 8); } while (0)
    const int total = BATCH * NHEAD * 4;
    if ((int)blockIdx.x >= total) return;
    AttnUnit nu; v4u qraw[4];
    {   const int lane = C.lane, crow8 = lane >> 3, cch = lane & 7;
        AT_DESC(blockIdx.x, 0, nu); AT_LOADKV(nu, nu.l0); AT_LOADQ(nu, 0); }
    for (int v = blockIdx.x; v < total; v += C.G) {
        int tid = C.tid; asm volatile("" : "+v"(tid));
        const int lane = tid & 63, r32 = lane & 31, hh = lane >> 5;
        const int crow8 = lane >> 3, cch = lane & 7;
        const int vtr_off = (4 * hh + ((lane & 15) >> 2)) * 64 + ((lane >> 4) & 1) * 32 + (lane & 3) * 8;
        const int bh = (v >> 1) & 127, sidx = ((v & 1) << 1) | (v >> 8), s = (sidx == 0) ? 0 : (sidx == 1) ? 3 : (sidx == 2) ? 1 : 2, h = bh & 15;
        const int row0 = (bh >> 4) * SEQ + 512 * s;
        __syncthreads();
        for (int i = tid; i < 4 * 576; i += 512) { const int c = i / 576, rem = i - c * 576, g = rem / 192, dist = rem - g * 192 + c - 32; ext[i + 16 * c] = (dist >= 0 && dist <= 128) ? bt[(g * 16 + h) * 132 + dist] : -1e30f; }
        __syncthreads();
        f32x16 oX0, oX1, oY0, oY1; float mX, lX, mY, lY; bf16x8v qfX[4], qfY[4];
#pragma unroll 1
        for (int step = 0; step < 4; ++step) {
            const int g = step < 2 ? step : 2, jx = step < 2 ? 1 : step - 2; const bool dbl = step < 2;
            const AttnUnit cu = nu;
            const bool has_next = (step < 3) || (v + C.G < total);
            if (has_next) { if (step < 3) AT_DESC(v, step + 1, nu); else AT_DESC(v + C.G, 0, nu); }
            AT_TILE2FRAG(qraw, 0, qfX);
            AT_ZERO(oX0, oX1, mX, lX); AT_ZERO(oY0, oY1, mY, lY);
            for (int kb = cu.l0; kb >= cu.kb_lo; kb -= 32) AT_STEP(kb);
            int t32 = tid & 31; asm volatile("" : "+v"(t32));
            const int tlX = (g == 0) ? 64 * wave + 32 * jx + t32 : (g == 1) ? 256 * (wave & 1) + (wave >> 1) + 4 * (32 * jx + t32) : 16 * t32 + 2 * wave + jx;
            const int tlY = (g == 0) ? tlX - 32 : tlX - 128;
            AT_COMBINE(g, oX0, oX1, mX, lX, tlX);
            if (dbl) { AT_COMBINE(g, oY0, oY1, mY, lY, tlY); __syncthreads(); }
        }
    }
#undef AT_DESC
#undef AT_LOADQ
#undef AT_LOADKV
#undef AT_TILE2FRAG
#undef AT_LOADQFRAG
#undef AT_STEP
#undef AT_ZERO
}
#undef AT_QBLOCK
#undef AT_COMBINE
enum { PH_PROLOGUE = 0, PH_FFN_IN_0, PH_FFN_OUT_0, PH_RNN_IN, PH_RNN_MID, PH_RNN_OUT, PH_FFN_IN_1, PH_FFN_OUT_1,
       PH_FFN_IN_2, PH_FFN_OUT_2, PH_QKV, PH_ATTN, PH_WO, PH_FFN_IN_3, PH_FFN_OUT_3, NPHASE };

__global__ void __launch_bounds__(NWAVES * 64, 2) fwd_kernel(Args args) {
    extern __shared__ __attribute__((aligned(16))) unsigned char lds_raw[];
    Ctx C; C.lds = (LAS unsigned char*)lds_raw; C.wave = __builtin_amdgcn_readfirstlane((int)threadIdx.x >> 6); C.lane = pg8::fresh_lane(); C.tid = C.wave * 64 + C.lane;
    C.G = gridDim.x; { const int bx = blockIdx.x; C.vcu = (C.G % 8 == 0) ? (bx % 8) * (C.G / 8) + bx / 8 : bx; }
    C.ws = args.ws;
    volatile LAS unsigned* MISC = (volatile LAS unsigned*)(C.lds + MISC_OFF);
    if (C.tid < 32) ((LAS unsigned*)(C.lds + MISC_OFF))[C.tid] = 0u;
    __syncthreads();
    unsigned* ctl = (unsigned*)args.ws;
    XcdBarrier bar; bar.bar = ctl + CW_BAR; bar.x = 0; bar.st = nullptr;
    const bool multi = (args.ph_hi - args.ph_lo) > 1;
    if (multi) bar = xcd_barrier_post(ctl + CW_BAR, MISC + 8, C.tid);
    for (int ph = args.ph_lo; ph < args.ph_hi; ++ph) {
        {
        { const int l_ = pg8::fresh_lane(); C.lane = l_; C.tid = C.wave * 64 + l_; }
        unsigned char* ws = args.ws;
        C.ws = ws; float* ssq = (float*)(ws + WS_SSQ); bf16* xb = (bf16*)(ws + WS_XB);
        switch (ph) {
        case PH_PROLOGUE: p_prologue(C, args); break;
        case PH_FFN_IN_0: case PH_FFN_IN_1: case PH_FFN_IN_2: case PH_FFN_IN_3: {
            if (ph != PH_FFN_IN_3) { const int f = (ph == PH_FFN_IN_0) ? 1 : (ph == PH_FFN_IN_1) ? 8 : 10, l = (ph == PH_FFN_IN_0) ? 4 : (ph == PH_FFN_IN_1) ? 10 : 12; spare_convert(C, args, f, l, (M / 256) * (2 * FF / 256)); }
            const bf16* Bt = (ph == PH_FFN_IN_3) ? (const bf16*)args.out : (const bf16*)(ws + (ph == PH_FFN_IN_0 ? WS_WIN0 : ph == PH_FFN_IN_1 ? WS_WIN1 : WS_WIN2));
            bf16* act = (bf16*)(ws + (ph == PH_FFN_IN_3 ? WS_ACT3 : WS_ACT));
            pg8::Gemm g{xb, Bt, M, 2 * FF, D}; pg8::StaticOrder S; S.init(M, 2 * FF, C.G, (int)blockIdx.x);
            fill_rstd(C.lds, S, ssq, C.tid);
            EpiSwiGLU E{(const LAS float*)(C.lds + RSTD_OFF), act};
            pg8::gemm_phase<EpiSwiGLU, pg8::StaticOrder, true, true>(C.lds, g, S, E, C.wave);
        } break;
        case PH_FFN_OUT_0: case PH_FFN_OUT_1: case PH_FFN_OUT_2: case PH_FFN_OUT_3: case PH_RNN_OUT: case PH_WO: {
            const bf16* A; const bf16* Bt; int K; float scale = 0.5f; const float* xin = args.out;
            if (ph == PH_FFN_OUT_0) { A = (const bf16*)(ws + WS_ACT); Bt = (const bf16*)(ws + WS_WOUT0); K = FF; xin = args.in[I_X]; }
            else if (ph == PH_FFN_OUT_1) { A = (const bf16*)(ws + WS_ACT); Bt = (const bf16*)(ws + WS_WOUT1); K = FF; }
            else if (ph == PH_FFN_OUT_2) { A = (const bf16*)(ws + WS_ACT); Bt = (const bf16*)(ws + WS_WOUT2); K = FF; }
            else if (ph == PH_FFN_OUT_3) { A = (const bf16*)(ws + WS_ACT3); Bt = (const bf16*)(ws + WS_WOUT3); K = FF; }
            else if (ph == PH_RNN_OUT) { A = (const bf16*)(ws + WS_Y); Bt = (const bf16*)(ws + WS_WROUT); K = DRNN; scale = 1.f; }
            else { A = (const bf16*)args.out + (size_t)8 * 1024 * 1024; Bt = (const bf16*)(ws + WS_WO); K = D; scale = 1.f; }
            float* xo = args.out;
#if RESID_BF16
            if (ph != PH_FFN_OUT_0) xin = nullptr;
            if (ph != PH_FFN_OUT_3) xo = nullptr;
#endif
            pg8::Gemm g{A, Bt, M, D, K}; pg8::StaticOrder S; S.init(M, D, C.G, (int)blockIdx.x);
            EpiRes E{xin, xo, xb, ssq, scale};
            pg8::gemm_phase<EpiRes, pg8::StaticOrder, false, true>(C.lds, g, S, E, C.wave);
        } break;
        case PH_RNN_IN: {
            spare_convert(C, args, 7, 8, (M / 256) * (2 * DRNN / 256));
            pg8::Gemm g{xb, (const bf16*)(ws + WS_WRIN), M, 2 * DRNN, D}; pg8::StaticOrder S; S.init(M, 2 * DRNN, C.G, (int)blockIdx.x);
            fill_rstd(C.lds, S, ssq, C.tid);
            EpiRnnIn E{(const LAS float*)(C.lds + RSTD_OFF), (bf16*)(ws + WS_G), (bf16*)(ws + WS_U)};
            pg8::gemm_phase<EpiRnnIn, pg8::StaticOrder, true, true>(C.lds, g, S, E, C.wave);
        } break;
        case PH_RNN_MID: p_rnn_mid(C, args); break;
        case PH_QKV: {
            pg8::Gemm g{xb, (const bf16*)(ws + WS_WQKV), M, NQKV, D}; pg8::StaticOrder S; S.init(M, NQKV, C.G, (int)blockIdx.x);
            if (C.tid < 128) ((LAS float*)(C.lds + GAIN_OFF))[C.tid] = (C.tid < 64) ? args.in[I_QGAIN][C.tid] * (0.125f * LOG2E) : args.in[I_KGAIN][C.tid - 64];
            fill_rstd(C.lds, S, ssq, C.tid);
            EpiQKV E{(const LAS float*)(C.lds + RSTD_OFF), (const LAS float*)(C.lds + GAIN_OFF), (bf16*)(ws + WS_QKV)};
            pg8::gemm_phase<EpiQKV, pg8::StaticOrder, true, true>(C.lds, g, S, E, C.wave);
        } break;
        case PH_ATTN: p_attn(C, (bf16*)args.out + (size_t)8 * 1024 * 1024); break;
        default: break;
        }
        if (ph + 1 < args.ph_hi) xcd_barrier(bar, C.wave * 64 + pg8::fresh_lane());
        }
    }
}

extern "C" void kernel_launch(void* const* d_in, const int* in_sizes, int n_in, void* d_out, int out_size, void* d_ws, size_t ws_size, hipStream_t stream) {
    static int grid = 0;
    if (grid == 0) {
        if (n_in != 18 || in_sizes[0] != M * D || out_size != M * D || ws_size < WS_END) { fprintf(stderr, "kernel_launch: unexpected shapes (n_in %d, in0 %d, out %d, ws %zu)\n", n_in, n_in > 0 ? in_sizes[0] : -1, out_size, ws_size); grid = -1; return; }
        int dev = 0, cus = 0, per_cu = 0;
        if (hipGetDevice(&dev) != hipSuccess || hipDeviceGetAttribute(&cus, hipDeviceAttributeMultiprocessorCount, dev) != hipSuccess) { fprintf(stderr, "kernel_launch: device query failed\n"); grid = -1; return; }
        if (hipFuncSetAttribute((const void*)fwd_kernel, hipFuncAttributeMaxDynamicSharedMemorySize, LDS_BYTES) != hipSuccess) { fprintf(stderr, "kernel_launch: hipFuncSetAttribute failed\n"); grid = -1; return; }
        if (hipOccupancyMaxActiveBlocksPerMultiprocessor(&per_cu, (const void*)fwd_kernel, NWAVES * 64, LDS_BYTES) != hipSuccess || per_cu < 1) { fprintf(stderr, "kernel_launch: occupancy query says %d blocks per CU\n", per_cu); (void)hipGetLastError(); grid = -1; return; }
        grid = cus;
    }
    if (grid < 0) return;
    if (hipMemsetAsync(d_ws, 0, CTL_ZERO_BYTES, stream) != hipSuccess) { fprintf(stderr, "kernel_launch: memset failed\n"); return; }
    Args a{};
    for (int i = 0; i < 18; ++i) a.in[i] = (const float*)d_in[i];
    a.out = (float*)d_out; a.ws = (unsigned char*)d_ws;
#if SINGLE_LAUNCH
    a.ph_lo = 0; a.ph_hi = NPHASE;
    hipLaunchKernelGGL(fwd_kernel, dim3(grid), dim3(NWAVES * 64), LDS_BYTES, stream, a);
#else
    for (int ph = 0; ph < NPHASE; ++ph) { a.ph_lo = ph; a.ph_hi = ph + 1; hipLaunchKernelGGL(fwd_kernel, dim3(grid), dim3(NWAVES * 64), LDS_BYTES, stream, a); }
#endif
}
```

Baseline: 1.646 ms.

## Tune GEMM grouping per phase, stage QKV stores via LDS, overlap rstd fill with loads

```diff
diff --git a/kernel.hip b/kernel.hip
--- a/kernel.hip
+++ b/kernel.hip
@@ -4,6 +4,11 @@
 
 #ifndef SINGLE_LAUNCH
 #define SINGLE_LAUNCH 1
+#define QKV_WGM 5
+#define FFNIN_WGM 3
+#define FFNIN3_WGM 8
+#define OUT_WGM 8
+#define RNNIN_WGM 3
 #endif
 
 namespace pg8 {
@@ -22,12 +27,12 @@
 struct Gemm { const bf16_t* A; const bf16_t* Bt; int M, N, K; };
 
 struct StaticOrder {
-    int nM, nN, nwg, G, c;
-    __host__ __device__ void init(int M, int N, int G_, int c_) { nM = M / BM; nN = N / BM; nwg = nM * nN; G = G_; c = c_; }
+    int nM, nN, nwg, G, c, wgm;
+    __host__ __device__ void init(int M, int N, int G_, int c_, int wgm_ = WGM) { nM = M / BM; nN = N / BM; nwg = nM * nN; G = G_; c = c_; wgm = wgm_; }
     __host__ __device__ bool next(int i, Unit& u) const {
         const long L = (long)i * G + c; if (L >= nwg) return false;
         int wgid = (int)L; { const int q = nwg / NXCD, r = nwg % NXCD, xcd = wgid % NXCD, off = wgid / NXCD; wgid = (xcd < r ? xcd * (q + 1) : r * (q + 1) + (xcd - r) * q) + off; }
-        const int nig = WGM * nN, gid = wgid / nig, fm = gid * WGM, gsz = (nM - fm) < WGM ? (nM - fm) : WGM;
+        const int nig = wgm * nN, gid = wgid / nig, fm = gid * wgm, gsz = (nM - fm) < wgm ? (nM - fm) : wgm;
         u.pm = fm + ((wgid % nig) % gsz); u.pn = (wgid % nig) / gsz; return true;
     }
     __device__ __forceinline__ void a_ready(const Unit&) const {}
@@ -36,9 +41,10 @@
 
 __device__ __forceinline__ unsigned cvt_pk_bf16(float lo, float hi) { unsigned r; asm volatile("v_cvt_pk_bf16_f32 %0, %1, %2" : "=v"(r) : "v"(lo), "v"(hi)); return r; }
 
-__device__ __forceinline__ int fresh_lane() { int l; asm volatile("v_mbcnt_lo_u32_b32 %0, -1, 0\n\tv_mbcnt_hi_u32_b32 %0, -1, %0" : "=v"(l)); return l; }
+__device__ __forceinline__ int fresh_lane() { int l; asm volatile("v_mbcnt_lo_u32_b32 %0, -1, 0\n\tv_mbcnt_hi_u32_b32 %0, -1, %0" : "=v"(l)); __builtin_assume(l >= 0 && l < 64); return l; }
 template <class Epi, class Sched, bool ALIGN_EPI = false, bool SP2 = false>
 __device__ __forceinline__ void gemm_phase(PG8_LAS unsigned char* lds, const Gemm g, const Sched& S, const Epi& E, const int wave_) {
+    __builtin_assume(wave_ >= 0 && wave_ < 8);
     int tid_ = wave_ * 64 + fresh_lane();
     const int tid = tid_, wid = wave_, lane = tid & 63, wr = wid >> 2, wc = wid & 3, fr = lane & 15, fq = lane >> 4;
     const int K = g.K, nt = K / BK;
@@ -78,12 +84,14 @@
     S.a_ready(cur);
     if constexpr (SP2) {
         PG8_STAGE(PG8_SB(0, 0), cB, voffB); PG8_STAGE(PG8_SB(0, 1), cB + hstep, voffB); PG8_STAGE(PG8_SA(0, 0), cA, voffA); PG8_STAGE(PG8_SA(0, 1), cA + hstep, voffA);
+        E.pre(S, tid);
         if (wr == 1) PG8_BAR;
         PG8_WAIT_V(2); PG8_BAR;
         PG8_STAGE(PG8_SB(1, 0), cB + kstep, voffB); PG8_STAGE(PG8_SA(1, 0), cA + kstep, voffA); PG8_STAGE(PG8_SB(1, 1), cB + hstep + kstep, voffB);
         PG8_WAIT_V(6); PG8_BAR;
     } else {
         PG8_STAGE(PG8_SB(0, 0), cB, voffB); PG8_STAGE(PG8_SA(0, 0), cA, voffA); PG8_STAGE(PG8_SB(0, 1), cB + hstep, voffB); PG8_STAGE(PG8_SA(0, 1), cA + hstep, voffA);
+        E.pre(S, tid);
         if (wr == 1) PG8_BAR;
         PG8_WAIT_V(4); PG8_BAR;
         PG8_STAGE(PG8_SB(1, 0), cB + kstep, voffB); PG8_STAGE(PG8_SA(1, 0), cA + kstep, voffA); PG8_STAGE(PG8_SB(1, 1), cB + hstep + kstep, voffB);
@@ -177,7 +185,7 @@
 #define RESID_BF16 1
 #endif
 constexpr size_t MiB = 1u << 20;
-constexpr size_t WS_CTL = 0, CTL_ZERO_BYTES = 1 * MiB;
+constexpr size_t WS_CTL = 0, CTL_ZERO_BYTES = 32 * 1024;
 constexpr size_t WS_SSQ = 1 * MiB;
 constexpr size_t WS_BIAS = 2 * MiB;
 constexpr size_t WS_XB = 3 * MiB;
@@ -186,23 +194,25 @@
 constexpr size_t WS_QKV = 55 * MiB;
 constexpr size_t QKV_SLAB = (size_t)M * 1024 * 2;
 constexpr size_t WS_TAIL = 343 * MiB;
-constexpr size_t WS_END = 349 * MiB;
+constexpr size_t WS_END = 351 * MiB;
 constexpr size_t WS_WIN0 = 55 * MiB, WS_WOUT0 = 66 * MiB, WS_WIN1 = 72 * MiB, WS_WOUT1 = 83 * MiB, WS_WIN2 = 89 * MiB, WS_WOUT2 = 100 * MiB;
 constexpr size_t WS_WRIN = 106 * MiB, WS_WROUT = 111 * MiB, WS_WA = 114 * MiB, WS_WX = 114 * MiB + 512 * 1024;
 constexpr size_t WS_ACT = 115 * MiB;
 constexpr size_t WS_G = 203 * MiB, WS_U = 243 * MiB, WS_Y = 283 * MiB;
 constexpr size_t WS_ATT = WS_QKV + 3 * QKV_SLAB;
-constexpr size_t WS_WOUT3 = WS_TAIL;
-constexpr size_t WS_ACT3 = WS_QKV;
+constexpr size_t WS_WOUT3 = WS_TAIL + 2 * MiB + 192 * 1024;
+constexpr size_t WS_WIN3 = 160 * MiB;
+constexpr size_t WS_ACT3 = 175 * MiB;
 static_assert(WS_Y + (size_t)M * DRNN * 2 <= WS_TAIL && WS_ACT + (size_t)M * FF * 2 <= WS_G && WS_WX + 327680 <= WS_ACT, "ws map");
 static_assert(WS_QKV + 9 * QKV_SLAB == WS_TAIL && WS_WOUT3 + (size_t)D * FF * 2 <= WS_END && RESID_BF16 == 1, "ws map");
 constexpr int CW_BAR = 4096;
 
 constexpr int RING_BYTES = 131072;
 constexpr int RSTD_OFF = RING_BYTES + 1024, RSTD_MAX_UNITS = 9, GAIN_OFF = RSTD_OFF + RSTD_MAX_UNITS * 256 * 4;
-constexpr int LDS_BYTES = 147456;
+constexpr int LDS_BYTES = 163840;
+constexpr int EPI_SCR_OFF = GAIN_OFF + 512, EPI_SCR_WAVE = 2048;
 constexpr int MISC_OFF = LDS_BYTES - 128;
-static_assert(GAIN_OFF + 512 <= LDS_BYTES - 128, "LDS map");
+static_assert(EPI_SCR_OFF % 16 == 0 && EPI_SCR_OFF + 8 * EPI_SCR_WAVE <= LDS_BYTES - 128, "LDS map");
 
 #define XB_TMO      128
 #define XB_XCNT(j)  (256  + 64 * (j))
@@ -254,10 +264,9 @@
             if (og + 1u == (tg + 1u) * nx) xb_add(&bar[XB_TOPGEN], 1u);
             else XB_SPIN(xb_ld(&bar[XB_TOPGEN]) == tg, bar);
             __builtin_amdgcn_fence(__ATOMIC_ACQUIRE, "agent");
-            xb_add(&bar[XB_XGEN(b.x)], 1u);
             asm volatile("s_waitcnt vmcnt(0)" ::: "memory");
         } else {
-            XB_SPIN(xb_ld(&bar[XB_XGEN(b.x)]) == gen, bar);
+            XB_SPIN(xb_ld(&bar[XB_TOPGEN]) == gen, bar);
             __builtin_amdgcn_fence(__ATOMIC_ACQUIRE, "agent");
             asm volatile("s_waitcnt vmcnt(0)" ::: "memory");
         }
@@ -298,6 +307,11 @@
 struct EpiSwiGLU {
     static constexpr bool PERM = true;
     const LAS float* rtab; bf16* act;
+    const float* ssqsrc;
+    template <class Sched> __device__ __forceinline__ void pre(const Sched& S, int tid) const {
+        LAS float* rt = (LAS float*)rtab; Unit u;
+        for (int i = 0; i < RSTD_MAX_UNITS && S.next(i, u); ++i) if ((tid >> 8) == (i & 1)) { const int r = tid & 255; rt[i * 256 + r] = row_rstd(ssqsrc, u.pm * 256 + r); }
+    }
     __device__ __forceinline__ void operator()(const f32x4 (&acc)[2][2][4][2], const Unit& u, int ui, int wr, int wc, int fr, int fq) const {
 #pragma unroll
         for (int ai = 0; ai < 2; ++ai)
@@ -319,9 +333,12 @@
 #ifndef RESID_BF16
 #define RESID_BF16 1
 #endif
+__device__ __forceinline__ float xsum_16_32(float x) { float a = x, b = x;
+    asm("s_nop 1\n\tv_permlane16_swap_b32 %0, %1\n\tv_add_f32 %0, %0, %1\n\tv_mov_b32 %1, %0\n\ts_nop 1\n\tv_permlane32_swap_b32 %0, %1\n\tv_add_f32 %0, %0, %1" : "+v"(a), "+v"(b)); return a; }
 struct EpiRes {
     static constexpr bool PERM = true;
     const float* xin; float* xout; bf16* xb; float* ssq; float scale;
+    template <class Sched> __device__ __forceinline__ void pre(const Sched&, int) const {}
     __device__ __forceinline__ void operator()(const f32x4 (&acc)[2][2][4][2], const Unit& u, int ui, int wr, int wc, int fr, int fq) const {
         if (xin) run<true>(acc, u, wr, wc, fr, fq); else run<false>(acc, u, wr, wc, fr, fq);
     }
@@ -344,12 +361,12 @@
                     const size_t off = (size_t)row * D + u.pn * 256 + bj * 128 + wc * 32 + 8 * fq;
                     const f32x4 y0 = xv[m][bj][0] + acc[ai][bj][m][0] * scale, y1 = xv[m][bj][1] + acc[ai][bj][m][1] * scale;
                     if (xout) { *(f32x4*)(xout + off) = y0; *(f32x4*)(xout + off + 4) = y1; }
-                    v4u w; w.x = pg8::cvt_pk_bf16(y0[0], y0[1]); w.y = pg8::cvt_pk_bf16(y0[2], y0[3]); w.z = pg8::cvt_pk_bf16(y1[0], y1[1]); w.w = pg8::cvt_pk_bf16(y1[2], y1[3]);
-                    *(v4u*)(xb + off) = w;
-                    ss += (y0[0] * y0[0] + y0[1] * y0[1]) + (y0[2] * y0[2] + y0[3] * y0[3]) + (y1[0] * y1[0] + y1[1] * y1[1]) + (y1[2] * y1[2] + y1[3] * y1[3]);
+                    else {
+                        v4u w; w.x = pg8::cvt_pk_bf16(y0[0], y0[1]); w.y = pg8::cvt_pk_bf16(y0[2], y0[3]); w.z = pg8::cvt_pk_bf16(y1[0], y1[1]); w.w = pg8::cvt_pk_bf16(y1[2], y1[3]);
+                        *(v4u*)(xb + off) = w;
+                        ss += (y0[0] * y0[0] + y0[1] * y0[1]) + (y0[2] * y0[2] + y0[3] * y0[3]) + (y1[0] * y1[0] + y1[1] * y1[1]) + (y1[2] * y1[2] + y1[3] * y1[3]); }
                 }
-                ss += __shfl_xor(ss, 16); ss += __shfl_xor(ss, 32);
-                if (fq == 0) ssq[(size_t)row * 16 + u.pn * 4 + wc] = ss;
+                if (!xout) { ss = xsum_16_32(ss); if (fq == 0) ssq[(size_t)row * 16 + u.pn * 4 + wc] = ss; }
             }
             asm volatile("" ::: "memory");
         }
@@ -358,6 +375,11 @@
 struct EpiRnnIn {
     static constexpr bool PERM = true;
     const LAS float* rtab; bf16* Gb; bf16* Ub;
+    const float* ssqsrc;
+    template <class Sched> __device__ __forceinline__ void pre(const Sched& S, int tid) const {
+        LAS float* rt = (LAS float*)rtab; Unit u;
+        for (int i = 0; i < RSTD_MAX_UNITS && S.next(i, u); ++i) if ((tid >> 8) == (i & 1)) { const int r = tid & 255; rt[i * 256 + r] = row_rstd(ssqsrc, u.pm * 256 + r); }
+    }
     template <bool GATE> __device__ __forceinline__ void run(const f32x4 (&acc)[2][2][4][2], const Unit& u, int ui, int wr, int wc, int fr, int fq, bf16* dstb, int pc) const {
 #pragma unroll
         for (int ai = 0; ai < 2; ++ai)
@@ -387,10 +409,16 @@
 };
 struct EpiQKV {
     static constexpr bool PERM = true;
-    const LAS float* rtab; const LAS float* gtab; bf16* qkv;
+    const LAS float* rtab; const LAS float* gtab; bf16* qkv; LAS unsigned char* scr;
+    const float* ssqsrc;
+    template <class Sched> __device__ __forceinline__ void pre(const Sched& S, int tid) const {
+        LAS float* rt = (LAS float*)rtab; Unit u;
+        for (int i = 0; i < RSTD_MAX_UNITS && S.next(i, u); ++i) if ((tid >> 8) == (i & 1)) { const int r = tid & 255; rt[i * 256 + r] = row_rstd(ssqsrc, u.pm * 256 + r); }
+    }
     __device__ __forceinline__ void operator()(const f32x4 (&acc)[2][2][4][2], const Unit& u, int ui, int wr, int wc, int fr, int fq) const {
         const int hs = u.pn * 4 + wc, kind = hs / 48, gh = hs - kind * 48, g = gh >> 4, h = gh & 15, l2d = 2 * g;
         bf16* slab = qkv + (size_t)(kind * 3 + g) * ((size_t)M * 1024);
+        LAS unsigned char* scrw = scr + (wr * 4 + wc) * EPI_SCR_WAVE;
         f32x4 gv[2][2];
 #pragma unroll
         for (int bj = 0; bj < 2; ++bj)
@@ -402,21 +430,29 @@
             for (int m = 0; m < 4; ++m) {
                 const int rl = ai * 128 + wr * 64 + m * 16 + fr, row = u.pm * 256 + rl;
                 const float rs = rtab[ui * 256 + rl];
-                f32x4 v[2][2]; float ss = 0.f;
-#pragma unroll
-                for (int bj = 0; bj < 2; ++bj)
-#pragma unroll
-                    for (int n = 0; n < 2; ++n) { v[bj][n] = acc[ai][bj][m][n] * rs; const f32x4 t = v[bj][n] * v[bj][n]; ss += (t[0] + t[1]) + (t[2] + t[3]); }
-                float rn = 1.f;
-                if (kind < 2) { ss += __shfl_xor(ss, 16); ss += __shfl_xor(ss, 32); rn = rsqrtf(ss * (1.0f / HD) + RMS_EPS); }
-                const int b = row >> 11, t = row & 2047, rres = t & ((1 << l2d) - 1), l = t >> l2d, L = 2048 >> l2d;
-                bf16* dst = slab + ((size_t)(b * 16 + h) * 2048 + rres * L + l) * 64 + 8 * fq;
+                float f = rs;
+                if (kind < 2) {
+                    f32x2 s2 = {0.f, 0.f};
+#pragma unroll
+                    for (int bj = 0; bj < 2; ++bj)
+#pragma unroll
+                        for (int n = 0; n < 2; ++n) { const f32x4 a = acc[ai][bj][m][n]; const f32x2 lo = {a[0], a[1]}, hi = {a[2], a[3]}; s2 = lo * lo + s2; s2 = hi * hi + s2; }
+                    const float ss = xsum_16_32(s2.x + s2.y);
+                    f = rs * __builtin_amdgcn_rsqf((rs * rs) * ss * (1.0f / HD) + RMS_EPS);
+                }
 #pragma unroll
                 for (int bj = 0; bj < 2; ++bj) {
-                    const f32x4 a0 = v[bj][0] * gv[bj][0] * rn, a1 = v[bj][1] * gv[bj][1] * rn;
+                    f32x4 a0 = acc[ai][bj][m][0] * f, a1 = acc[ai][bj][m][1] * f;
+                    if (kind < 2) { a0 *= gv[bj][0]; a1 *= gv[bj][1]; }
                     v4u w; w.x = pg8::cvt_pk_bf16(a0[0], a0[1]); w.y = pg8::cvt_pk_bf16(a0[2], a0[3]); w.z = pg8::cvt_pk_bf16(a1[0], a1[1]); w.w = pg8::cvt_pk_bf16(a1[2], a1[3]);
-                    *(v4u*)(dst + 32 * bj) = w;
+                    *(LAS v4u*)(scrw + fr * 128 + (((4 * bj + fq) ^ (fr & 7)) << 4)) = w;
                 }
+                const int r8 = (fq << 1) | (fr >> 3), c8 = fr & 7, rbase = u.pm * 256 + ai * 128 + wr * 64 + m * 16;
+                const v4u dA = *(const LAS v4u*)(scrw + r8 * 128 + ((c8 ^ r8) << 4)), dB = *(const LAS v4u*)(scrw + (8 + r8) * 128 + ((c8 ^ r8) << 4));
+                {   const int rowA = rbase + r8, b = rowA >> 11, t = rowA & 2047, rres = t & ((1 << l2d) - 1), l = t >> l2d, L = 2048 >> l2d;
+                    *(v4u*)(slab + ((size_t)(b * 16 + h) * 2048 + rres * L + l) * 64 + 8 * c8) = dA; }
+                {   const int rowB = rbase + 8 + r8, b = rowB >> 11, t = rowB & 2047, rres = t & ((1 << l2d) - 1), l = t >> l2d, L = 2048 >> l2d;
+                    *(v4u*)(slab + ((size_t)(b * 16 + h) * 2048 + rres * L + l) * 64 + 8 * c8) = dB; }
             }
     }
 };
@@ -627,12 +663,13 @@
 #pragma unroll
                 for (int sp = 0; sp < 2; ++sp) { const bf16x8v asel = half ? af[4 + 2 * cb + sp] : af[2 * cb + sp];
                     ufa[cb] = __builtin_amdgcn_mfma_f32_32x32x16_bf16(asel, idf[sp], ufa[cb], 0, 0, 0); }
+            const float nba[2] = {-LOG2E * ba[0], -LOG2E * ba[1]}, nbx[2] = {-LOG2E * bx[0], -LOG2E * bx[1]};
 #pragma unroll
             for (int cb = 0; cb < 2; ++cb)
 #pragma unroll
                 for (int e = 0; e < 16; ++e) {
                     const float uf = ufa[cb][e];
-                    const float r = fast_sigmoid(acc[0][cb][e] + ba[cb]), ii = fast_sigmoid(acc[1][cb][e] + bx[cb]);
+                    const float r = __builtin_amdgcn_rcpf(1.f + __builtin_amdgcn_exp2f(__builtin_fmaf(acc[0][cb][e], -LOG2E, nba[cb]))), ii = __builtin_amdgcn_rcpf(1.f + __builtin_amdgcn_exp2f(__builtin_fmaf(acc[1][cb][e], -LOG2E, nbx[cb])));
                     const float av = __builtin_amdgcn_exp2f(r * spl[cb]);
                     const float bv = __builtin_amdgcn_sqrtf(fmaxf(1.f - av * av, 0.f)) * (ii * uf);
                     acc[0][cb][e] = av; acc[1][cb][e] = bv;
@@ -749,6 +786,7 @@
 #define AT_LOADQFRAG(U, ROW0, FR) do { v4u q_[4]; _Pragma("unroll") for (int i_ = 0; i_ < 4; ++i_) q_[i_] = *(const v4u*)((U).qrows + ((ROW0) + 8 * i_ + crow8) * HD + cch * 8); AT_TILE2FRAG(q_, 0, FR); } while (0)
 #define AT_STEP(KB) do { const int kb_ = (KB); \
             bf16x8v kf[4]; \
+            __builtin_amdgcn_s_setprio(3);                                     \
             if (dbl && kb_ == cu.l0 - 32) AT_TILE2FRAG(qraw, 0, qfY);            \
             _Pragma("unroll") for (int i = 0; i < 4; ++i) *(LAS v4u*)(vt + (cch >> 2) * 2048 + (8 * i + crow8) * 64 + (cch & 3) * 16) = vvn[i]; \
             AT_TILE2FRAG(kfn, 0, kf); \
@@ -756,6 +794,7 @@
                 const bf16* kblk_ = instep_ ? cu.kres + (size_t)(kb_ - 32) * HD : nu.kres + (size_t)nu.l0 * HD; const bf16* vblk_ = instep_ ? cu.vres + (size_t)(kb_ - 32) * HD : nu.vres + (size_t)nu.l0 * HD; \
                 _Pragma("unroll") for (int i_ = 0; i_ < 4; ++i_) { vvn[i_] = *(const v4u*)(vblk_ + (8 * i_ + crow8) * HD + cch * 8); kfn[i_] = *(const v4u*)(kblk_ + (8 * i_ + crow8) * HD + cch * 8); } \
                 if (!instep_) AT_LOADQ(nu, 0); else if (dbl && kb_ == cu.l0) AT_LOADQ(cu, -32); } \
+            __builtin_amdgcn_s_setprio(0); \
             const int ebX = cu.eoff + cu.l0 + r32 - kb_ - 4 * hh + 32 - 3 + 591 * ((r32 + 1) & 3);     \
             if (kb_ >= cu.l0 - 128) { AT_QBLOCK(qfX, oX0, oX1, mX, lX, ebX); } \
             if (dbl && kb_ < cu.l0) { AT_QBLOCK(qfY, oY0, oY1, mY, lY, ebX - 32); } \
@@ -766,11 +805,11 @@
         U = attn_unit(QKV, g_, bh_, ll_, st_ < 2); } while (0)
 #define AT_LOADQ(U, R0) do { _Pragma("unroll") for (int i_ = 0; i_ < 4; ++i_) qraw[i_] = *(const v4u*)((U).qrows + ((R0) + 8 * i_ + crow8) * HD + cch * 8); } while (0)
     const int total = BATCH * NHEAD * 4;
-    if ((int)blockIdx.x >= total) return;
+    if (C.vcu >= total) return;
     AttnUnit nu; v4u qraw[4];
     {   const int lane = C.lane, crow8 = lane >> 3, cch = lane & 7;
-        AT_DESC(blockIdx.x, 0, nu); AT_LOADKV(nu, nu.l0); AT_LOADQ(nu, 0); }
-    for (int v = blockIdx.x; v < total; v += C.G) {
+        AT_DESC(C.vcu, 0, nu); AT_LOADKV(nu, nu.l0); AT_LOADQ(nu, 0); }
+    for (int v = C.vcu; v < total; v += C.G) {
         int tid = C.tid; asm volatile("" : "+v"(tid));
         const int lane = tid & 63, r32 = lane & 31, hh = lane >> 5;
         const int crow8 = lane >> 3, cch = lane & 7;
@@ -831,11 +870,10 @@
         case PH_PROLOGUE: p_prologue(C, args); break;
         case PH_FFN_IN_0: case PH_FFN_IN_1: case PH_FFN_IN_2: case PH_FFN_IN_3: {
             if (ph != PH_FFN_IN_3) { const int f = (ph == PH_FFN_IN_0) ? 1 : (ph == PH_FFN_IN_1) ? 8 : 10, l = (ph == PH_FFN_IN_0) ? 4 : (ph == PH_FFN_IN_1) ? 10 : 12; spare_convert(C, args, f, l, (M / 256) * (2 * FF / 256)); }
-            const bf16* Bt = (ph == PH_FFN_IN_3) ? (const bf16*)args.out : (const bf16*)(ws + (ph == PH_FFN_IN_0 ? WS_WIN0 : ph == PH_FFN_IN_1 ? WS_WIN1 : WS_WIN2));
+            const bf16* Bt = (ph == PH_FFN_IN_3) ? (const bf16*)(ws + WS_WIN3) : (const bf16*)(ws + (ph == PH_FFN_IN_0 ? WS_WIN0 : ph == PH_FFN_IN_1 ? WS_WIN1 : WS_WIN2));
             bf16* act = (bf16*)(ws + (ph == PH_FFN_IN_3 ? WS_ACT3 : WS_ACT));
-            pg8::Gemm g{xb, Bt, M, 2 * FF, D}; pg8::StaticOrder S; S.init(M, 2 * FF, C.G, (int)blockIdx.x);
-            fill_rstd(C.lds, S, ssq, C.tid);
-            EpiSwiGLU E{(const LAS float*)(C.lds + RSTD_OFF), act};
+            pg8::Gemm g{xb, Bt, M, 2 * FF, D}; pg8::StaticOrder S; S.init(M, 2 * FF, C.G, (int)blockIdx.x, (ph == PH_FFN_IN_3) ? FFNIN3_WGM : FFNIN_WGM);
+            EpiSwiGLU E{(const LAS float*)(C.lds + RSTD_OFF), act, ssq};
             pg8::gemm_phase<EpiSwiGLU, pg8::StaticOrder, true, true>(C.lds, g, S, E, C.wave);
         } break;
         case PH_FFN_OUT_0: case PH_FFN_OUT_1: case PH_FFN_OUT_2: case PH_FFN_OUT_3: case PH_RNN_OUT: case PH_WO: {
@@ -846,28 +884,27 @@
             else if (ph == PH_FFN_OUT_3) { A = (const bf16*)(ws + WS_ACT3); Bt = (const bf16*)(ws + WS_WOUT3); K = FF; }
             else if (ph == PH_RNN_OUT) { A = (const bf16*)(ws + WS_Y); Bt = (const bf16*)(ws + WS_WROUT); K = DRNN; scale = 1.f; }
             else { A = (const bf16*)args.out + (size_t)8 * 1024 * 1024; Bt = (const bf16*)(ws + WS_WO); K = D; scale = 1.f; }
+            if (ph == PH_WO) { const v4u* src_ = (const v4u*)args.out; v4u* dst_ = (v4u*)(ws + WS_WIN3); for (int i = (int)blockIdx.x * 512 + C.tid; i < (2 * FF * D * 2) / 16; i += C.G * 512) dst_[i] = __builtin_nontemporal_load(src_ + i); }
             float* xo = args.out;
 #if RESID_BF16
-            if (ph != PH_FFN_OUT_0) xin = nullptr;
+            xin = nullptr;
             if (ph != PH_FFN_OUT_3) xo = nullptr;
 #endif
-            pg8::Gemm g{A, Bt, M, D, K}; pg8::StaticOrder S; S.init(M, D, C.G, (int)blockIdx.x);
+            pg8::Gemm g{A, Bt, M, D, K}; pg8::StaticOrder S; S.init(M, D, C.G, (int)blockIdx.x, OUT_WGM);
             EpiRes E{xin, xo, xb, ssq, scale};
             pg8::gemm_phase<EpiRes, pg8::StaticOrder, false, true>(C.lds, g, S, E, C.wave);
         } break;
         case PH_RNN_IN: {
             spare_convert(C, args, 7, 8, (M / 256) * (2 * DRNN / 256));
-            pg8::Gemm g{xb, (const bf16*)(ws + WS_WRIN), M, 2 * DRNN, D}; pg8::StaticOrder S; S.init(M, 2 * DRNN, C.G, (int)blockIdx.x);
-            fill_rstd(C.lds, S, ssq, C.tid);
-            EpiRnnIn E{(const LAS float*)(C.lds + RSTD_OFF), (bf16*)(ws + WS_G), (bf16*)(ws + WS_U)};
+            pg8::Gemm g{xb, (const bf16*)(ws + WS_WRIN), M, 2 * DRNN, D}; pg8::StaticOrder S; S.init(M, 2 * DRNN, C.G, (int)blockIdx.x, RNNIN_WGM);
+            EpiRnnIn E{(const LAS float*)(C.lds + RSTD_OFF), (bf16*)(ws + WS_G), (bf16*)(ws + WS_U), ssq};
             pg8::gemm_phase<EpiRnnIn, pg8::StaticOrder, true, true>(C.lds, g, S, E, C.wave);
         } break;
         case PH_RNN_MID: p_rnn_mid(C, args); break;
         case PH_QKV: {
-            pg8::Gemm g{xb, (const bf16*)(ws + WS_WQKV), M, NQKV, D}; pg8::StaticOrder S; S.init(M, NQKV, C.G, (int)blockIdx.x);
+            pg8::Gemm g{xb, (const bf16*)(ws + WS_WQKV), M, NQKV, D}; pg8::StaticOrder S; S.init(M, NQKV, C.G, (int)blockIdx.x, QKV_WGM);
             if (C.tid < 128) ((LAS float*)(C.lds + GAIN_OFF))[C.tid] = (C.tid < 64) ? args.in[I_QGAIN][C.tid] * (0.125f * LOG2E) : args.in[I_KGAIN][C.tid - 64];
-            fill_rstd(C.lds, S, ssq, C.tid);
-            EpiQKV E{(const LAS float*)(C.lds + RSTD_OFF), (const LAS float*)(C.lds + GAIN_OFF), (bf16*)(ws + WS_QKV)};
+            EpiQKV E{(const LAS float*)(C.lds + RSTD_OFF), (const LAS float*)(C.lds + GAIN_OFF), (bf16*)(ws + WS_QKV), C.lds + EPI_SCR_OFF, ssq};
             pg8::gemm_phase<EpiQKV, pg8::StaticOrder, true, true>(C.lds, g, S, E, C.wave);
         } break;
         case PH_ATTN: p_attn(C, (bf16*)args.out + (size_t)8 * 1024 * 1024); break;
```

Result: faster. 1.580 ms (-4.0%).
